# Kernel optimization log

Measured on AMD Instinct MI355X. Metric: run time of the kernel, lower is better.

Reference implementation:

```python
"""Two-layer bidirectional hybrid encoder trunk (parallel gated branches).

Inputs: x (BATCH, SEQ, D_MODEL) float32 plus learned parameters (per-layer tensors stacked on a leading DEPTH axis).
Output: (BATCH, SEQ, D_MODEL).

16 learned meta tokens are prepended (positions 0..15). Each layer: RMSNorm -> one combined input projection whose
columns feed three parallel token mixers plus their SiLU gate paths plus the per-branch sigmoid merge gates:
  A) Hyena order-2 gated two-sided long convolution (implicit filters, FFT convolution, width-3 short convs)
  B) FNet Fourier mixing: real part of the 2-D DFT over (positions, group channels), 4 channel groups
  C) 2-D neighbourhood attention on the 64-wide token grid (min(8,ROWS) x 16 window, 2-D relative bias)
     plus the 16 meta tokens as always-visible keys
Each branch output * SiLU(gate) -> projection to D_MODEL -> * sigmoid(merge gate) -> sum -> output projection -> residual.
A final RMSNorm is applied and the meta tokens are dropped.
"""
import math
import numpy as np
import jax
import jax.numpy as jnp
from jax import lax

D_MODEL = 2048
BATCH = 1
SEQ = 16384
DEPTH = 2

N_META = 16
GRID_W = 64
C_HY = 1024
HY_ORDER = 2
HY_EMB = 33
HY_HID = 64
SHORT_K = 3
C_FN = 1024
FN_GROUPS = 4
C_NA = 1024
NA_HEADS = 16
NA_HEAD_DIM = C_NA // NA_HEADS
NA_KH_MAX = 8
NA_KW = 16
NA_QB = 16
NA_KU = 32
N_BRANCH = 3
EPS = 1e-6
NEG_INF = -1e30
SPLIT_SIZES = ((HY_ORDER + 1) * C_HY, C_HY, C_FN, C_FN, 3 * C_NA, C_NA, N_BRANCH * D_MODEL)
N_IN = sum(SPLIT_SIZES)


def rmsnorm(x, g):
    xf = x.astype(jnp.float32)
    y = xf * lax.rsqrt(jnp.mean(xf * xf, axis=-1, keepdims=True) + EPS)
    return (y * g.astype(jnp.float32)).astype(x.dtype)


def short_conv(x, w, b):
    L = x.shape[1]
    p = SHORT_K // 2
    xp = jnp.pad(x, ((0, 0), (p, p), (0, 0)))
    y = xp[:, 0:L] * w[0]
    for j in range(1, SHORT_K):
        y = y + xp[:, j:j + L] * w[j]
    return y + b


def hyena_filters(L, w1, b1, w2, b2, w3, b3, w4, freq, decay):
    f32 = jnp.float32
    t = jnp.linspace(0.0, 1.0, L, dtype=f32)[:, None]
    bands = (HY_EMB - 1) // 2
    w = 2.0 * math.pi * jnp.arange(L, dtype=f32)[:, None] / L
    f = jnp.linspace(1e-4, bands - 1, bands, dtype=f32)[None, :]
    z = jnp.concatenate([t, jnp.cos(f * w), -jnp.sin(f * w)], axis=-1)
    fr = freq.astype(f32)
    h = jnp.sin(fr * (z @ w1.astype(f32) + b1.astype(f32)))
    h = jnp.sin(fr * (h @ w2.astype(f32) + b2.astype(f32)))
    h = jnp.sin(fr * (h @ w3.astype(f32) + b3.astype(f32)))
    h = (h @ w4.astype(f32)).reshape(L, HY_ORDER, 2, C_HY)
    h = h * jnp.exp(-t[:, :, None, None] * jnp.abs(decay.astype(f32)))
    hf = h[:, :, 0]
    hb = h[:, :, 1]
    k = jnp.concatenate([hf, jnp.zeros((1, HY_ORDER, C_HY), f32), hb[1:][::-1]], axis=0)
    return jnp.fft.rfft(k, axis=0)


def fftconv(v, kf, skip):
    L = v.shape[1]
    vf = jnp.fft.rfft(v.astype(jnp.float32), n=2 * L, axis=1)
    y = jnp.fft.irfft(vf * kf[None], n=2 * L, axis=1)[:, :L]
    return y + v.astype(jnp.float32) * skip.astype(jnp.float32)


def hyena_mixer(u, x1, x2, kf, skip):
    z = fftconv(u, kf[:, 0], skip[0])
    z = x1.astype(jnp.float32) * z
    z = fftconv(z, kf[:, 1], skip[1])
    z = x2.astype(jnp.float32) * z
    return z.astype(u.dtype)


def fourier_mixer(xb):
    B, L, C = xb.shape
    xg = xb.astype(jnp.float32).reshape(B, L, FN_GROUPS, C // FN_GROUPS)
    y = jnp.fft.fft2(xg, axes=(1, 3), norm='ortho').real
    return y.reshape(B, L, C).astype(xb.dtype)


def na_tables(rows):
    kh = min(NA_KH_MAX, rows)
    rs = np.clip(np.arange(rows) - kh // 2, 0, rows - kh)
    cs = np.clip(np.arange(GRID_W) - NA_KW // 2, 0, GRID_W - NA_KW)
    ncb = GRID_W // NA_QB
    cu = np.clip(np.arange(ncb) * NA_QB - NA_KW // 2, 0, GRID_W - NA_KU)
    col_idx = cu[:, None] + np.arange(NA_KU)[None, :]
    qcol = np.arange(ncb)[:, None] * NA_QB + np.arange(NA_QB)[None, :]
    kcol = col_idx[:, None, :]
    qcs = cs[qcol][:, :, None]
    mask = (kcol >= qcs) & (kcol < qcs + NA_KW)
    dc_idx = np.clip(kcol - qcol[:, :, None] + NA_KW - 1, 0, 2 * NA_KW - 2)
    return kh, rs, col_idx, mask, dc_idx


def neighborhood_attention(q, k, v, rpb, meta_bias):
    B, Lt, _ = q.shape
    n = Lt - N_META
    rows = n // GRID_W
    kh, rs, col_idx, mask, dc_idx = na_tables(rows)
    H, dh = NA_HEADS, NA_HEAD_DIM
    scale = dh ** -0.5
    f32 = jnp.float32

    def heads(t):
        return t.reshape(B, Lt, H, dh).transpose(0, 2, 1, 3)

    qh, kh_, vh = heads(q), heads(k), heads(v)
    q_m, k_m, v_m = qh[:, :, :N_META], kh_[:, :, :N_META], vh[:, :, :N_META]

    def grid(t):
        return t[:, :, N_META:].reshape(B, H, rows, GRID_W, dh)

    q_g, k_g, v_g = grid(qh), grid(kh_), grid(vh)
    mb = meta_bias.astype(f32)
    rpb32 = rpb.astype(f32)

    s_m = jnp.einsum('bhqd,bhmd->bhqm', q_m, k_m).astype(f32) * scale + mb[None, :, None, :]
    o_m = jnp.einsum('bhqm,bhmd->bhqd', jax.nn.softmax(s_m, axis=-1).astype(v.dtype), v_m)

    ncb = GRID_W // NA_QB

    def row(args):
        q_r, r, r0 = args
        kb = lax.dynamic_slice_in_dim(k_g, r0, kh, axis=2)[:, :, :, col_idx]
        vb = lax.dynamic_slice_in_dim(v_g, r0, kh, axis=2)[:, :, :, col_idx]
        qb = q_r.reshape(B, H, ncb, NA_QB, dh)
        s_g = jnp.einsum('bhnqd,bhrnkd->bhnqrk', qb, kb).astype(f32) * scale
        dr = r0 + jnp.arange(kh, dtype=jnp.int32) - r + (NA_KH_MAX - 1)
        bias = jnp.take(rpb32, dr, axis=1)[:, :, dc_idx]
        s_g = s_g + bias.transpose(0, 2, 3, 1, 4)[None]
        s_g = jnp.where(mask[:, :, None, :], s_g, NEG_INF)
        s_x = jnp.einsum('bhnqd,bhmd->bhnqm', qb, k_m).astype(f32) * scale + mb[None, :, None, None, :]
        s = jnp.concatenate([s_g.reshape(B, H, ncb, NA_QB, kh * NA_KU), s_x], axis=-1)
        p = jax.nn.softmax(s, axis=-1).astype(v.dtype)
        p_g = p[..., :kh * NA_KU].reshape(B, H, ncb, NA_QB, kh, NA_KU)
        p_x = p[..., kh * NA_KU:]
        o = jnp.einsum('bhnqrk,bhrnkd->bhnqd', p_g, vb) + jnp.einsum('bhnqm,bhmd->bhnqd', p_x, v_m)
        return o.reshape(B, H, GRID_W, dh)

    o_rows = lax.map(row, (jnp.moveaxis(q_g, 2, 0), jnp.arange(rows, dtype=jnp.int32),
                           jnp.asarray(rs, dtype=jnp.int32)))
    o_g = jnp.moveaxis(o_rows, 0, 2).reshape(B, H, n, dh)
    o = jnp.concatenate([o_m, o_g], axis=2)
    return o.transpose(0, 2, 1, 3).reshape(B, Lt, C_NA)


def mixer_layer(h, norm_g, w_in, conv_w, conv_b, w1, b1, w2, b2, w3, b3, w4, freq, decay, skip,
                rpb, meta_bias, w_a, w_b, w_c, w_out):
    L = h.shape[1]
    xn = rmsnorm(h, norm_g)
    z = xn @ w_in
    idx = [int(i) for i in np.cumsum(SPLIT_SIZES)[:-1]]
    hy_in, hy_gate, fn_in, fn_gate, qkv, na_gate, merge = jnp.split(z, idx, axis=-1)
    hy_in = short_conv(hy_in, conv_w, conv_b)
    u, x1, x2 = jnp.split(hy_in, HY_ORDER + 1, axis=-1)
    kf = hyena_filters(L, w1, b1, w2, b2, w3, b3, w4, freq, decay)
    y_a = hyena_mixer(u, x1, x2, kf, skip) * jax.nn.silu(hy_gate)
    y_b = fourier_mixer(fn_in) * jax.nn.silu(fn_gate)
    q, k, v = jnp.split(qkv, 3, axis=-1)
    y_c = neighborhood_attention(q, k, v, rpb, meta_bias) * jax.nn.silu(na_gate)
    g_a, g_b, g_c = jnp.split(jax.nn.sigmoid(merge), N_BRANCH, axis=-1)
    m = g_a * (y_a @ w_a) + g_b * (y_b @ w_b) + g_c * (y_c @ w_c)
    return h + m @ w_out


def setup_inputs(seed: int = 0) -> dict:
    key = jax.random.key(seed)
    ks = jax.random.split(key, 24)

    def nrm(k, shape, std):
        return std * jax.random.normal(k, shape, jnp.float32)

    L = SEQ + N_META
    decay0 = jnp.linspace(math.log(1e-2) / 1.5, math.log(1e-2) / 0.3, C_HY, dtype=jnp.float32)
    return {
        'x': nrm(ks[0], (BATCH, SEQ, D_MODEL), 1.0),
        'meta_tokens': nrm(ks[1], (N_META, D_MODEL), 1.0),
        'norm_g': 1.0 + nrm(ks[2], (DEPTH, D_MODEL), 0.02),
        'w_in': nrm(ks[3], (DEPTH, D_MODEL, N_IN), D_MODEL ** -0.5),
        'hy_conv_w': nrm(ks[4], (DEPTH, SHORT_K, (HY_ORDER + 1) * C_HY), SHORT_K ** -0.5),
        'hy_conv_b': nrm(ks[5], (DEPTH, (HY_ORDER + 1) * C_HY), 0.02),
        'hy_flt_w1': nrm(ks[6], (DEPTH, HY_EMB, HY_HID), HY_EMB ** -0.5),
        'hy_flt_b1': nrm(ks[7], (DEPTH, HY_HID), 0.1),
        'hy_flt_w2': nrm(ks[8], (DEPTH, HY_HID, HY_HID), HY_HID ** -0.5),
        'hy_flt_b2': nrm(ks[9], (DEPTH, HY_HID), 0.1),
        'hy_flt_w3': nrm(ks[10], (DEPTH, HY_HID, HY_HID), HY_HID ** -0.5),
        'hy_flt_b3': nrm(ks[11], (DEPTH, HY_HID), 0.1),
        'hy_flt_w4': nrm(ks[12], (DEPTH, HY_HID, HY_ORDER * 2 * C_HY), 0.5 * L ** -0.5),
        'hy_flt_freq': 1.0 + nrm(ks[13], (DEPTH, HY_HID), 0.1),
        'hy_decay': jnp.broadcast_to(decay0, (DEPTH, HY_ORDER, 2, C_HY)) + nrm(ks[14], (DEPTH, HY_ORDER, 2, C_HY), 0.1),
        'hy_skip': nrm(ks[15], (DEPTH, HY_ORDER, C_HY), 0.5),
        'na_rpb': nrm(ks[16], (DEPTH, NA_HEADS, 2 * NA_KH_MAX - 1, 2 * NA_KW - 1), 0.1),
        'na_meta_bias': nrm(ks[17], (DEPTH, NA_HEADS, N_META), 0.1),
        'w_branch_a': nrm(ks[18], (DEPTH, C_HY, D_MODEL), C_HY ** -0.5),
        'w_branch_b': nrm(ks[19], (DEPTH, C_FN, D_MODEL), C_FN ** -0.5),
        'w_branch_c': nrm(ks[20], (DEPTH, C_NA, D_MODEL), C_NA ** -0.5),
        'w_out': nrm(ks[21], (DEPTH, D_MODEL, D_MODEL), D_MODEL ** -0.5),
        'final_g': 1.0 + nrm(ks[22], (D_MODEL,), 0.02),
    }


def reference(x, meta_tokens, norm_g, w_in, hy_conv_w, hy_conv_b, hy_flt_w1, hy_flt_b1, hy_flt_w2,
              hy_flt_b2, hy_flt_w3, hy_flt_b3, hy_flt_w4, hy_flt_freq, hy_decay, hy_skip, na_rpb,
              na_meta_bias, w_branch_a, w_branch_b, w_branch_c, w_out, final_g):
    B = x.shape[0]
    meta = jnp.broadcast_to(meta_tokens[None].astype(x.dtype), (B, N_META, D_MODEL))
    h = jnp.concatenate([meta, x], axis=1)
    for i in range(DEPTH):
        h = mixer_layer(h, norm_g[i], w_in[i], hy_conv_w[i], hy_conv_b[i],
                        hy_flt_w1[i], hy_flt_b1[i], hy_flt_w2[i], hy_flt_b2[i], hy_flt_w3[i], hy_flt_b3[i],
                        hy_flt_w4[i], hy_flt_freq[i], hy_decay[i], hy_skip[i],
                        na_rpb[i], na_meta_bias[i], w_branch_a[i], w_branch_b[i], w_branch_c[i], w_out[i])
    return rmsnorm(h, final_g)[:, N_META:]
```

## Files before the change

kernel.hip:

```cpp
#include <hip/hip_runtime.h>
#include <hip/hip_cooperative_groups.h>
#include <cstdio>
namespace cg = cooperative_groups;

#define LAS __attribute__((address_space(3)))
typedef unsigned short bf16_t;
typedef short bf16x8 __attribute__((ext_vector_type(8)));
typedef float f32x4 __attribute__((ext_vector_type(4)));
typedef unsigned u32x4 __attribute__((ext_vector_type(4)));
typedef unsigned u32x2 __attribute__((ext_vector_type(2)));

constexpr int L_TOK = 16400, LP = 16640, DM = 2048, NIN = 16384, NMETA = 16, NMAIN = 16384;
constexpr int FN1 = 164, FN2 = 100, FN1P = 192, PROWS = FN2 * FN1P;
constexpr int NTHREADS = 512, LDS_BYTES = 155648;

constexpr size_t SZ_H = (size_t)LP * DM * 4, SZ_XN = (size_t)LP * DM * 2, SZ_XNP = (size_t)PROWS * DM * 2;
constexpr size_t OFF_H = 0;
constexpr size_t OFF_XN = OFF_H + SZ_H;
constexpr size_t OFF_XNP = OFF_XN + SZ_XN;
constexpr size_t OFF_A1 = OFF_XN;
constexpr size_t SZ_A1 = (size_t)FN1 * 1024 * 2 * 128 * 2;
constexpr size_t OFF_HYOUT = OFF_A1 + SZ_A1;
constexpr size_t SZ_HYOUT = (size_t)1024 * LP * 2;
static_assert(OFF_HYOUT + SZ_HYOUT <= OFF_XNP + SZ_XNP, "alias overflow");
constexpr size_t OFF_WT = OFF_XNP + SZ_XNP;
constexpr size_t OFF_WEFF = OFF_WT + (size_t)NIN * DM * 2;
constexpr size_t OFF_WA = OFF_WEFF + (size_t)2048 * 2048 * 2;
constexpr size_t SZ_WBR = (size_t)2048 * 1024 * 2;
constexpr size_t OFF_WO = OFF_WA + 3 * SZ_WBR;
constexpr size_t OFF_HYIN = OFF_WO + (size_t)2048 * 2048 * 2;
constexpr size_t OFF_GATE = OFF_HYIN + (size_t)3072 * LP * 2;
constexpr size_t SZ_GATE = (size_t)LP * 1024 * 2;
constexpr size_t OFF_QKV = OFF_GATE + 3 * SZ_GATE;
constexpr size_t OFF_MERGE = OFF_QKV + (size_t)LP * 3072 * 2;
constexpr size_t OFF_ZT = OFF_MERGE + (size_t)LP * 6144 * 2;
constexpr size_t SZ_ZT = (size_t)2048 * PROWS * 2;
constexpr size_t OFF_M = OFF_ZT;
static_assert(SZ_XN <= SZ_ZT, "alias overflow");
constexpr size_t OFF_FA = OFF_ZT + SZ_ZT;
constexpr size_t OFF_FB = OFF_FA + (size_t)512 * 384 * 2;
constexpr size_t OFF_H3 = OFF_FB + (size_t)FN1 * 256 * 256 * 2;
constexpr size_t WS_END = OFF_H3 + (size_t)2 * L_TOK * 64 * 4;
constexpr size_t HS_HEO = 0, HS_CORR = 131328, HS_Z2 = HS_CORR + 65536, HS_G2F = HS_Z2 + 65792, HS_G2B = HS_G2F + 65792, HS_STRIDE = HS_G2B + 65792;
static_assert(HS_STRIDE * 256 <= (size_t)NMAIN * DM * 4, "scratch overflow");

struct Params {
    const float* x; const float* meta; const float* norm_g; const float* w_in; const float* conv_w; const float* conv_b;
    const float* f_w1; const float* f_b1; const float* f_w2; const float* f_b2; const float* f_w3; const float* f_b3; const float* f_w4;
    const float* f_freq; const float* decay; const float* skip; const float* rpb; const float* meta_bias;
    const float* w_a; const float* w_b; const float* w_c; const float* w_out; const float* final_g;
    float* out; unsigned char* ws;
};

__device__ __forceinline__ int opaque_tid() { int t = threadIdx.x; asm volatile("" : "+v"(t)); return t; }
__device__ __forceinline__ float bf2f(bf16_t b) { return __uint_as_float(((unsigned)b) << 16); }
__device__ __forceinline__ bf16_t f2bf(float f) { unsigned u = __float_as_uint(f); u += 0x7FFFu + ((u >> 16) & 1u); return (bf16_t)(u >> 16); }
__device__ __forceinline__ unsigned cvt_pk_bf16(float lo, float hi) { unsigned r; asm volatile("v_cvt_pk_bf16_f32 %0, %1, %2" : "=v"(r) : "v"(lo), "v"(hi)); return r; }
__device__ __forceinline__ float lo_bf(unsigned u) { return __uint_as_float(u << 16); }
__device__ __forceinline__ float hi_bf(unsigned u) { return __uint_as_float(u & 0xffff0000u); }
__device__ __forceinline__ float silu_f(float v) { return v * __builtin_amdgcn_rcpf(1.0f + __expf(-v)); }
__device__ __forceinline__ float sigm_f(float v) { return __builtin_amdgcn_rcpf(1.0f + __expf(-v)); }
__device__ __forceinline__ float wave_sum(float v) {
#pragma unroll
    for (int o = 32; o >= 1; o >>= 1) v += __shfl_xor(v, o);
    return v;
}

namespace pg8 {
constexpr int BM = 256, BK = 64, HALF = 128, HTB = HALF * BK * 2, STAGE_BYTES = 8 * HTB;
__device__ __forceinline__ int lds_byte(int r, int c) { const int st = (r >> 4) * 2 + (c >> 5), rr = r & 15, cc = c & 31, ob = rr * 64 + cc * 2; return st * 1024 + (ob ^ (((ob >> 9) & 1) << 5)); }
__device__ __forceinline__ void stage_rc(int b, int& R, int& C) { const int st = b / 1024, sb = b % 1024, swz = sb ^ (((sb >> 9) & 1) << 5); R = (st >> 1) * 16 + swz / 64; C = (st & 1) * 32 + (swz % 64) / 2; }
__device__ __forceinline__ int perm32(int rho) { const int n = rho >> 4, i = rho & 15; return 8 * (i >> 2) + 4 * n + (i & 3); }

struct Unit { int pm, pn, aux; size_t offA, offB; };
struct Gemm { const char* base; int lda, ldb, nt, ksplit; long jumpA, jumpB; };

__device__ __forceinline__ void tile_map(int wgid, int nM, int nN, int& pm, int& pn) {
    const int nwg = nM * nN;
    { const int q = nwg / 8, r = nwg % 8, xcd = wgid % 8, off = wgid / 8; wgid = (xcd < r ? xcd * (q + 1) : r * (q + 1) + (xcd - r) * q) + off; }
    const int nig = 8 * nN, gid = wgid / nig, fm = gid * 8, gsz = (nM - fm) < 8 ? (nM - fm) : 8;
    pm = fm + ((wgid % nig) % gsz); pn = (wgid % nig) / gsz;
}

template <class Epi, class Sched>
__device__ __forceinline__ void gemm_phase(LAS unsigned char* lds, const Gemm g, const Sched& S, const Epi& E) {
    const int tid = opaque_tid(), wid = __builtin_amdgcn_readfirstlane(tid >> 6), lane = tid & 63, wr = wid >> 2, wc = wid & 3, fr = lane & 15, fq = lane >> 4;
    const int nt = g.nt;
    unsigned voffA[2], voffB[2];
#pragma unroll
    for (int i = 0; i < 2; ++i) { int R, C; stage_rc(tid * 16 + i * 8192, R, C); const int Rb = (R & ~31) + perm32(R & 31);
        voffA[i] = (unsigned)(R * g.lda + C) * 2u; voffB[i] = (unsigned)(Rb * g.ldb + C) * 2u; }
    const size_t kstep = (size_t)(BK * 2);
    const size_t hstepA = (size_t)HALF * g.lda * 2, hstepB = (size_t)HALF * g.ldb * 2;
    const unsigned ldsw = (unsigned)wid * 1024u;
    const int aoff = lds_byte(wr * 64 + fr, fq * 8), boff = lds_byte(wc * 32 + fr, fq * 8);
#define PG8_KA(p, t) ((p) + (size_t)(t) * kstep + ((t) >= g.ksplit ? g.jumpA : 0l))
#define PG8_KB(p, t) ((p) + (size_t)(t) * kstep + ((t) >= g.ksplit ? g.jumpB : 0l))
#define PG8_SA(b, h) (((b) * 2 + (h)) * HTB)
#define PG8_SB(b, h) ((4 + (b) * 2 + (h)) * HTB)
#define PG8_STAGE(bufoff, gbase, voff) do { _Pragma("unroll") for (int _i = 0; _i < 2; ++_i) \
        __builtin_amdgcn_global_load_lds((const unsigned*)((const char*)(gbase) + (voff)[_i]), (LAS unsigned*)(lds + (bufoff) + ldsw + _i * 8192), 16, 0, 0); } while (0)
#define PG8_LDA(dst, b, h) do { _Pragma("unroll") for (int m = 0; m < 4; ++m) _Pragma("unroll") for (int k = 0; k < 2; ++k) dst[m][k] = *(const LAS bf16x8*)(lds + PG8_SA(b, h) + aoff + m * 2048 + k * 1024); } while (0)
#define PG8_LDB(dst, b, h) do { _Pragma("unroll") for (int n = 0; n < 2; ++n) _Pragma("unroll") for (int k = 0; k < 2; ++k) dst[n][k] = *(const LAS bf16x8*)(lds + PG8_SB(b, h) + boff + n * 2048 + k * 1024); } while (0)
#define PG8_MMA(ai, bj, At, Bt) do { __builtin_amdgcn_s_setprio(1); _Pragma("unroll") for (int m = 0; m < 4; ++m) _Pragma("unroll") for (int n = 0; n < 2; ++n) _Pragma("unroll") for (int k = 0; k < 2; ++k) \
        acc[ai][bj][m][n] = __builtin_amdgcn_mfma_f32_16x16x32_bf16(Bt[n][k], At[m][k], acc[ai][bj][m][n], 0, 0, 0); __builtin_amdgcn_s_setprio(0); } while (0)
#define PG8_WAIT_V(n) asm volatile("s_waitcnt vmcnt(" #n ")" ::: "memory")
#define PG8_WAIT_L(n) asm volatile("s_waitcnt lgkmcnt(" #n ")" ::: "memory")
#define PG8_BAR __builtin_amdgcn_s_barrier()
#define PG8_SCHED __builtin_amdgcn_sched_barrier(0)
    Unit cur, nxt; int ui = 0;
    if (!S.next(0, cur)) return;
    f32x4 acc[2][2][4][2];
#pragma unroll
    for (int a = 0; a < 2; ++a)
#pragma unroll
        for (int b = 0; b < 2; ++b)
#pragma unroll
            for (int m = 0; m < 4; ++m)
#pragma unroll
                for (int n = 0; n < 2; ++n) acc[a][b][m][n] = (f32x4){0.f, 0.f, 0.f, 0.f};
    bf16x8 At[4][2], B0[2][2], B1[2][2];
    const char* cA = g.base + cur.offA; const char* cB = g.base + cur.offB;
    PG8_STAGE(PG8_SB(0, 0), cB, voffB); PG8_STAGE(PG8_SA(0, 0), cA, voffA); PG8_STAGE(PG8_SB(0, 1), cB + hstepB, voffB); PG8_STAGE(PG8_SA(0, 1), cA + hstepA, voffA);
    if (wr == 1) PG8_BAR;
    PG8_WAIT_V(4); PG8_BAR;
    PG8_STAGE(PG8_SB(1, 0), PG8_KB(cB, 1), voffB); PG8_STAGE(PG8_SA(1, 0), PG8_KA(cA, 1), voffA); PG8_STAGE(PG8_SB(1, 1), PG8_KB(cB, 1) + hstepB, voffB);
    PG8_WAIT_V(6); PG8_BAR;
    for (;;) {
        const bool has_next = S.next(ui + 1, nxt);
        const char* nA = has_next ? g.base + nxt.offA : cA; const char* nB = has_next ? g.base + nxt.offB : cB;
        for (int t = 0; t < nt; t += 2) {
            const bool last = (t == nt - 2);
            const char* a1 = PG8_KA(cA, t + 1);
            const char* a2 = last ? nA : PG8_KA(cA, t + 2); const char* b2 = last ? nB : PG8_KB(cB, t + 2);
            const char* a3 = last ? PG8_KA(nA, 1) : PG8_KA(cA, t + 3); const char* b3 = last ? PG8_KB(nB, 1) : PG8_KB(cB, t + 3);
            PG8_LDB(B0, 0, 0); PG8_SCHED; PG8_LDA(At, 0, 0); PG8_STAGE(PG8_SA(1, 1), a1 + hstepA, voffA);
            PG8_WAIT_L(8); PG8_BAR; PG8_WAIT_L(0); PG8_MMA(0, 0, At, B0); PG8_BAR; PG8_SCHED;
            PG8_LDB(B1, 0, 1); PG8_STAGE(PG8_SB(0, 0), b2, voffB);
            PG8_BAR; PG8_WAIT_L(0); PG8_MMA(0, 1, At, B1); PG8_BAR;
            PG8_LDA(At, 0, 1); PG8_STAGE(PG8_SA(0, 0), a2, voffA);
            PG8_BAR; PG8_WAIT_L(0); PG8_MMA(1, 0, At, B0); PG8_BAR; PG8_SCHED;
            PG8_STAGE(PG8_SB(0, 1), b2 + hstepB, voffB);
            PG8_WAIT_V(6); PG8_BAR; PG8_MMA(1, 1, At, B1); PG8_BAR;
            PG8_LDB(B0, 1, 0); PG8_SCHED; PG8_LDA(At, 1, 0); PG8_STAGE(PG8_SA(0, 1), a2 + hstepA, voffA);
            PG8_WAIT_L(8); PG8_BAR; PG8_WAIT_L(0); PG8_MMA(0, 0, At, B0); PG8_BAR; PG8_SCHED;
            PG8_LDB(B1, 1, 1); PG8_STAGE(PG8_SB(1, 0), b3, voffB);
            PG8_BAR; PG8_WAIT_L(0); PG8_MMA(0, 1, At, B1); PG8_BAR;
            PG8_LDA(At, 1, 1); PG8_STAGE(PG8_SA(1, 0), a3, voffA);
            PG8_BAR; PG8_WAIT_L(0); PG8_MMA(1, 0, At, B0); PG8_BAR; PG8_SCHED;
            PG8_STAGE(PG8_SB(1, 1), b3 + hstepB, voffB);
            PG8_WAIT_V(6); PG8_BAR; PG8_MMA(1, 1, At, B1); PG8_BAR;
        }
        E(acc, cur, wr, wc, fr, fq);
        if (!has_next) break;
#pragma unroll
        for (int a = 0; a < 2; ++a)
#pragma unroll
            for (int b = 0; b < 2; ++b)
#pragma unroll
                for (int m = 0; m < 4; ++m)
#pragma unroll
                    for (int n = 0; n < 2; ++n) acc[a][b][m][n] = (f32x4){0.f, 0.f, 0.f, 0.f};
        cur = nxt; cA = nA; cB = nB; ++ui;
    }
    PG8_WAIT_V(0);
    if (wr == 0) PG8_BAR;
    PG8_BAR;
#undef PG8_KA
#undef PG8_KB
#undef PG8_SA
#undef PG8_SB
#undef PG8_STAGE
#undef PG8_LDA
#undef PG8_LDB
#undef PG8_MMA
#undef PG8_WAIT_V
#undef PG8_WAIT_L
#undef PG8_BAR
#undef PG8_SCHED
}
}
using pg8::Unit; using pg8::Gemm;
#define ACC_T const f32x4 (&acc)[2][2][4][2]

enum { K_TOK = 0, K_HYIN = 1, K_F0 = 2, K_FNA = 3, K_FNB = 4, K_BR = 5, K_OUT = 6, K_IN = 7 };
struct SchedAny {
    int kind, G, c;
    __device__ __forceinline__ bool next(int i, Unit& u) const {
        const long Lx = (long)i * G + c;
        switch (kind) {
        case K_IN: {
            if (Lx < 3120) { int pn; pg8::tile_map((int)Lx, 65, 48, u.pm, pn); u.pn = pn < 4 ? 12 + pn : 16 + pn; u.aux = K_TOK;
                u.offA = OFF_XN + (size_t)u.pm * 256 * DM * 2; u.offB = OFF_WT + (size_t)u.pn * 256 * DM * 2; return true; }
            if (Lx < 3900) { pg8::tile_map((int)Lx - 3120, 12, 65, u.pm, u.pn); u.aux = K_HYIN;
                u.offA = OFF_WT + (size_t)u.pm * 256 * DM * 2; u.offB = OFF_XN + (size_t)u.pn * 256 * DM * 2; return true; }
            if (Lx < 4500) { pg8::tile_map((int)Lx - 3900, 8, 75, u.pm, u.pn); u.aux = K_F0;
                u.offA = OFF_WEFF + (size_t)u.pm * 256 * DM * 2; u.offB = OFF_XNP + (size_t)u.pn * 256 * DM * 2; return true; }
            return false; }
        case K_TOK: {
            if (Lx >= 65l * 48) return false; int pn; pg8::tile_map((int)Lx, 65, 48, u.pm, pn); u.pn = pn < 4 ? 12 + pn : 16 + pn; u.aux = 0;
            u.offA = OFF_XN + (size_t)u.pm * 256 * DM * 2; u.offB = OFF_WT + (size_t)u.pn * 256 * DM * 2; return true; }
        case K_HYIN: {
            if (Lx >= 12l * 65) return false; pg8::tile_map((int)Lx, 12, 65, u.pm, u.pn); u.aux = 0;
            u.offA = OFF_WT + (size_t)u.pm * 256 * DM * 2; u.offB = OFF_XN + (size_t)u.pn * 256 * DM * 2; return true; }
        case K_F0: {
            if (Lx >= 8l * 75) return false; pg8::tile_map((int)Lx, 8, 75, u.pm, u.pn); u.aux = 0;
            u.offA = OFF_WEFF + (size_t)u.pm * 256 * DM * 2; u.offB = OFF_XNP + (size_t)u.pn * 256 * DM * 2; return true; }
        case K_FNA: {
            if (Lx >= 2l * 400) return false; pg8::tile_map((int)Lx, 2, 400, u.pm, u.pn); u.aux = 0;
            u.offA = OFF_FA + (size_t)u.pm * 256 * 384 * 2; u.offB = OFF_ZT + (size_t)u.pn * 256 * FN1P * 2; return true; }
        case K_FNB: {
            if (Lx >= 164l * 4) return false; u.aux = (int)(Lx >> 2); u.pm = 0; u.pn = (int)(Lx & 3);
            u.offA = OFF_FB + (size_t)u.aux * 256 * 256 * 2; u.offB = OFF_A1 + (size_t)u.aux * 1024 * 256 * 2 + (size_t)u.pn * 256 * 256 * 2; return true; }
        case K_BR: {
            const int T = (i / 3) * G + c; if (T >= 64 * 8) return false; const int br = i % 3; pg8::tile_map(T, 64, 8, u.pm, u.pn); u.aux = br;
            u.offA = OFF_GATE + (size_t)br * SZ_GATE + (size_t)u.pm * 256 * 1024 * 2; u.offB = OFF_WA + (size_t)br * SZ_WBR + (size_t)u.pn * 256 * 1024 * 2; return true; }
        default: {
            if (Lx >= 64l * 8) return false; pg8::tile_map((int)Lx, 64, 8, u.pm, u.pn); u.aux = 0;
            u.offA = OFF_M + (size_t)u.pm * 256 * DM * 2; u.offB = OFF_WO + (size_t)u.pn * 256 * DM * 2; return true; }
        }
    }
};
#define ROWFENCE asm volatile("" ::: "memory")
#define HARDFENCE do { asm volatile("" ::: "memory"); __builtin_amdgcn_sched_barrier(0); } while (0)
struct EpiAny {
    int kind; unsigned char* ws; int layer; const float* xin; const float* metain;
    __device__ __forceinline__ void operator()(ACC_T, const Unit& u, int wr, int wc, int fr, int fq) const {
        const int rl0 = wr * 64 + fr, cl0 = wc * 32 + 8 * fq;
        const int ek = kind == K_IN ? u.aux : kind;
        if (ek == K_TOK) {
            const int t = u.pn; unsigned char* dst; unsigned ld; int c0, act;
            if (t < 16)      { dst = ws + OFF_GATE;               ld = 1024; c0 = (t - 12) * 256; act = 1; }
            else if (t < 24) { dst = ws + OFF_GATE + SZ_GATE;     ld = 1024; c0 = (t - 20) * 256; act = 1; }
            else if (t < 36) { dst = ws + OFF_QKV;                ld = 3072; c0 = (t - 24) * 256; act = 0; }
            else if (t < 40) { dst = ws + OFF_GATE + 2 * SZ_GATE; ld = 1024; c0 = (t - 36) * 256; act = 1; }
            else             { dst = ws + OFF_MERGE;              ld = 6144; c0 = (t - 40) * 256; act = 2; }
#pragma unroll
            for (int ai = 0; ai < 2; ++ai)
#pragma unroll
                for (int m = 0; m < 4; ++m) { const unsigned row = (unsigned)(u.pm * 256 + ai * 128 + m * 16 + rl0);
#pragma unroll
                    for (int bj = 0; bj < 2; ++bj) { const unsigned off = (row * ld + (unsigned)(c0 + bj * 128 + cl0)) * 2u; f32x4 v0 = acc[ai][bj][m][0], v1 = acc[ai][bj][m][1];
                        if (act == 1) {
#pragma unroll
                            for (int j = 0; j < 4; ++j) { v0[j] = silu_f(v0[j]); v1[j] = silu_f(v1[j]); } }
                        else if (act == 2) {
#pragma unroll
                            for (int j = 0; j < 4; ++j) { v0[j] = sigm_f(v0[j]); v1[j] = sigm_f(v1[j]); } }
                        u32x4 w; w.x = cvt_pk_bf16(v0[0], v0[1]); w.y = cvt_pk_bf16(v0[2], v0[3]); w.z = cvt_pk_bf16(v1[0], v1[1]); w.w = cvt_pk_bf16(v1[2], v1[3]);
                        *(u32x4*)(dst + off) = w; }
                    ROWFENCE; }
        } else if (ek == K_HYIN || ek == K_F0) {
            unsigned char* dst = ws + (ek == K_HYIN ? OFF_HYIN : OFF_ZT); const unsigned ld = ek == K_HYIN ? LP : PROWS;
#pragma unroll
            for (int ai = 0; ai < 2; ++ai)
#pragma unroll
                for (int m = 0; m < 4; ++m) { const unsigned row = (unsigned)(u.pm * 256 + ai * 128 + m * 16 + rl0);
#pragma unroll
                    for (int bj = 0; bj < 2; ++bj) { const unsigned off = (row * ld + (unsigned)(u.pn * 256 + bj * 128 + cl0)) * 2u; const f32x4 v0 = acc[ai][bj][m][0], v1 = acc[ai][bj][m][1];
                        u32x4 w; w.x = cvt_pk_bf16(v0[0], v0[1]); w.y = cvt_pk_bf16(v0[2], v0[3]); w.z = cvt_pk_bf16(v1[0], v1[1]); w.w = cvt_pk_bf16(v1[2], v1[3]);
                        *(u32x4*)(dst + off) = w; }
                    ROWFENCE; }
        } else if (ek == K_FNA) {
            unsigned char* dst = ws + OFF_A1;
#pragma unroll
            for (int ai = 0; ai < 2; ++ai)
#pragma unroll
                for (int m = 0; m < 4; ++m) { const int k1 = ai * 128 + m * 16 + rl0;
                    if (k1 < FN1) {
#pragma unroll
                        for (int bj = 0; bj < 2; ++bj)
#pragma unroll
                            for (int n = 0; n < 2; ++n) { const int col = u.pn * 256 + bj * 128 + cl0 + 4 * n; const int ch = col / FN2, l2 = col - ch * FN2; const f32x4 v = acc[ai][bj][m][n];
                                u32x2 w; w.x = cvt_pk_bf16(v[0], v[1]); w.y = cvt_pk_bf16(v[2], v[3]);
                                *(u32x2*)(dst + ((unsigned)((k1 * 1024 + ch) * 2 + u.pm) * 128u + (unsigned)l2) * 2u) = w; } }
                    ROWFENCE; }
        } else if (ek == K_FNB) {
            unsigned char* dst = ws + OFF_GATE + SZ_GATE; const float scale = 1.0f / sqrtf((float)L_TOK * 256.0f);
#pragma unroll
            for (int ai = 0; ai < 2; ++ai)
#pragma unroll
                for (int m = 0; m < 4; ++m) { const int k2 = ai * 128 + m * 16 + rl0;
                    if (k2 < FN2) { const unsigned row = (unsigned)(u.aux + FN1 * k2);
#pragma unroll
                        for (int bj = 0; bj < 2; ++bj) { const unsigned off = (row * 1024u + (unsigned)(u.pn * 256 + bj * 128 + cl0)) * 2u; const u32x4 g = *(const u32x4*)(dst + off);
                            const f32x4 v0 = acc[ai][bj][m][0] * scale, v1 = acc[ai][bj][m][1] * scale;
                            u32x4 w; w.x = cvt_pk_bf16(v0[0] * lo_bf(g.x), v0[1] * hi_bf(g.x)); w.y = cvt_pk_bf16(v0[2] * lo_bf(g.y), v0[3] * hi_bf(g.y));
                            w.z = cvt_pk_bf16(v1[0] * lo_bf(g.z), v1[1] * hi_bf(g.z)); w.w = cvt_pk_bf16(v1[2] * lo_bf(g.w), v1[3] * hi_bf(g.w));
                            *(u32x4*)(dst + off) = w; } }
                    ROWFENCE; }
        } else if (ek == K_BR) {
            unsigned char* dst = ws + OFF_M; const unsigned char* mg = ws + OFF_MERGE; const int br = u.aux;
#pragma unroll
            for (int ai = 0; ai < 2; ++ai) { u32x4 gq[4][2], oq[4][2];
#pragma unroll
                for (int m = 0; m < 4; ++m) { const unsigned row = (unsigned)(u.pm * 256 + ai * 128 + m * 16 + rl0);
#pragma unroll
                    for (int bj = 0; bj < 2; ++bj) { const unsigned col = (unsigned)(u.pn * 256 + bj * 128 + cl0);
                        gq[m][bj] = *(const u32x4*)(mg + (row * 6144u + (unsigned)br * 2048u + col) * 2u);
                        if (br > 0) oq[m][bj] = *(const u32x4*)(dst + (row * (unsigned)DM + col) * 2u); else oq[m][bj] = (u32x4){0u, 0u, 0u, 0u}; } }
#pragma unroll
                for (int m = 0; m < 4; ++m) { const unsigned row = (unsigned)(u.pm * 256 + ai * 128 + m * 16 + rl0);
#pragma unroll
                    for (int bj = 0; bj < 2; ++bj) { const unsigned col = (unsigned)(u.pn * 256 + bj * 128 + cl0); const unsigned off = (row * (unsigned)DM + col) * 2u;
                        const u32x4 g = gq[m][bj], o = oq[m][bj]; const f32x4 v0 = acc[ai][bj][m][0], v1 = acc[ai][bj][m][1];
                        const float r0 = v0[0] * lo_bf(g.x) + lo_bf(o.x), r1 = v0[1] * hi_bf(g.x) + hi_bf(o.x), r2 = v0[2] * lo_bf(g.y) + lo_bf(o.y), r3 = v0[3] * hi_bf(g.y) + hi_bf(o.y);
                        const float r4 = v1[0] * lo_bf(g.z) + lo_bf(o.z), r5 = v1[1] * hi_bf(g.z) + hi_bf(o.z), r6 = v1[2] * lo_bf(g.w) + lo_bf(o.w), r7 = v1[3] * hi_bf(g.w) + hi_bf(o.w);
                        u32x4 w; w.x = cvt_pk_bf16(r0, r1); w.y = cvt_pk_bf16(r2, r3); w.z = cvt_pk_bf16(r4, r5); w.w = cvt_pk_bf16(r6, r7);
                        *(u32x4*)(dst + off) = w; } }
                ROWFENCE; }
        } else {
            unsigned char* dst = ws + OFF_H;
#pragma unroll
            for (int ai = 0; ai < 2; ++ai) { f32x4 oq[4][2][2];
#pragma unroll
                for (int m = 0; m < 4; ++m) { const unsigned row = (unsigned)(u.pm * 256 + ai * 128 + m * 16 + rl0);
                    const float* srow = layer == 0 ? (row < (unsigned)NMETA ? metain + (size_t)row * DM : xin + (size_t)(row - NMETA) * DM) : (const float*)(dst + (size_t)row * DM * 4);
#pragma unroll
                    for (int bj = 0; bj < 2; ++bj) { const unsigned col = (unsigned)(u.pn * 256 + bj * 128 + cl0); oq[m][bj][0] = *(const f32x4*)(srow + col); oq[m][bj][1] = *(const f32x4*)(srow + col + 4); } }
#pragma unroll
                for (int m = 0; m < 4; ++m) { const unsigned row = (unsigned)(u.pm * 256 + ai * 128 + m * 16 + rl0);
#pragma unroll
                    for (int bj = 0; bj < 2; ++bj) { const unsigned off = (row * (unsigned)DM + (unsigned)(u.pn * 256 + bj * 128 + cl0)) * 4u;
                        *(f32x4*)(dst + off) = oq[m][bj][0] + acc[ai][bj][m][0]; *(f32x4*)(dst + off + 16) = oq[m][bj][1] + acc[ai][bj][m][1]; } }
                ROWFENCE; }
        }
    }
};

__device__ void phase_prep0(const Params& p, unsigned char* smem) {
    const int tid = opaque_tid(), bid = blockIdx.x, G = gridDim.x;
    const size_t gtid = (size_t)bid * NTHREADS + tid, gstride = (size_t)G * NTHREADS;
    { bf16_t* fa = (bf16_t*)(p.ws + OFF_FA);
      for (size_t i = gtid; i < (size_t)512 * 384; i += gstride) { const int row = (int)(i / 384), col = (int)(i % 384); const int po = row >> 8, k1 = row & 255, pi = col / 192, l1 = col % 192; float v = 0.f;
          if (k1 < FN1 && l1 < FN1) { const int r = (k1 * l1) % FN1; const float a = 2.0f * (float)r / (float)FN1; const float cs = cospif(a), sn = sinpif(a);
              v = (po == 0) ? (pi == 0 ? cs : sn) : (pi == 0 ? -sn : cs); }
          fa[i] = f2bf(v); } }
    { bf16_t* fb = (bf16_t*)(p.ws + OFF_FB);
      for (size_t i = gtid; i < (size_t)FN1 * 65536; i += gstride) { const int k1 = (int)(i >> 16), k2 = (int)((i >> 8) & 255), kk = (int)(i & 255), part = kk >> 7, l2 = kk & 127; float v = 0.f;
          if (k2 < FN2 && l2 < FN2) { const int lp = k1 + FN1 * k2; const int r = (l2 * lp) % L_TOK; const float a = 2.0f * (float)r / (float)L_TOK; v = part == 0 ? cospif(a) : sinpif(a); }
          fb[i] = f2bf(v); } }
    { float* w1s = (float*)smem;
      float* w2s = w1s + 33 * 64;
      float* w3s = w2s + 64 * 64;
      const int lane = tid & 63, wv = tid >> 6;
      for (int layer = 0; layer < 2; ++layer) {
          __syncthreads();
          for (int i = tid; i < 33 * 64; i += NTHREADS) w1s[i] = p.f_w1[layer * 33 * 64 + i];
          for (int i = tid; i < 64 * 64; i += NTHREADS) { w2s[i] = p.f_w2[layer * 4096 + i]; w3s[i] = p.f_w3[layer * 4096 + i]; }
          __syncthreads();
          const float b1 = p.f_b1[layer * 64 + lane], b2 = p.f_b2[layer * 64 + lane], b3 = p.f_b3[layer * 64 + lane], fr = p.f_freq[layer * 64 + lane];
          bf16_t* h3 = (bf16_t*)(p.ws + OFF_H3) + (size_t)layer * L_TOK * 64;
          for (int lag = bid * 8 + wv; lag < L_TOK; lag += G * 8) {
              const float tt = (float)lag / (float)(L_TOK - 1); const float w = 6.283185307179586f * (float)lag / (float)L_TOK;
              float z = 0.f;
              if (lane == 0) z = tt;
              else if (lane < 33) { const int j = (lane - 1) & 15; const float f = 1e-4f + (float)j * ((15.0f - 1e-4f) / 15.0f); const float a = f * w; z = lane < 17 ? cosf(a) : -sinf(a); }
              float a1 = b1;
#pragma unroll 3
              for (int i = 0; i < 33; ++i) a1 += __shfl(z, i) * w1s[i * 64 + lane];
              const float h1 = sinf(fr * a1);
              float a2 = b2;
#pragma unroll 8
              for (int i = 0; i < 64; ++i) a2 += __shfl(h1, i) * w2s[i * 64 + lane];
              const float h2 = sinf(fr * a2);
              float a3 = b3;
#pragma unroll 8
              for (int i = 0; i < 64; ++i) a3 += __shfl(h2, i) * w3s[i * 64 + lane];
              h3[(size_t)lag * 64 + lane] = f2bf(sinf(fr * a3));
          }
      }
      __syncthreads(); }
}

__device__ __forceinline__ void convert_tile(const float* src, int K, int N, bf16_t* dst, int kt, int nt_, float* tile  ) {
    const int tid = opaque_tid();
    __syncthreads();
#pragma unroll
    for (int ps = 0; ps < 2; ++ps) { const int kl = ps * 32 + (tid >> 4), n4 = (tid & 15) * 4;
        const f32x4 v = *(const f32x4*)(src + (size_t)(kt * 64 + kl) * N + nt_ * 64 + n4);
        tile[kl * 65 + n4] = v[0]; tile[kl * 65 + n4 + 1] = v[1]; tile[kl * 65 + n4 + 2] = v[2]; tile[kl * 65 + n4 + 3] = v[3]; }
    __syncthreads();
    const int nl = tid >> 3, k8 = (tid & 7) * 8;
    u32x4 w; w.x = cvt_pk_bf16(tile[(k8 + 0) * 65 + nl], tile[(k8 + 1) * 65 + nl]); w.y = cvt_pk_bf16(tile[(k8 + 2) * 65 + nl], tile[(k8 + 3) * 65 + nl]);
    w.z = cvt_pk_bf16(tile[(k8 + 4) * 65 + nl], tile[(k8 + 5) * 65 + nl]); w.w = cvt_pk_bf16(tile[(k8 + 6) * 65 + nl], tile[(k8 + 7) * 65 + nl]);
    *(u32x4*)(dst + (size_t)(nt_ * 64 + nl) * K + kt * 64 + k8) = w;
}

__device__ void phase_p1(const Params& p, int layer, unsigned char* smem) {
    const int tid = opaque_tid(), bid = blockIdx.x, G = gridDim.x;
    float* tile = (float*)smem;
    { const float* win = p.w_in + (size_t)layer * DM * NIN;
      for (int t = bid; t < 32 * 256; t += G) convert_tile(win, DM, NIN, (bf16_t*)(p.ws + OFF_WT), t & 31, t >> 5, tile);
      for (int br = 0; br < 3; ++br) { const float* wsrc = (br == 0 ? p.w_a : br == 1 ? p.w_b : p.w_c) + (size_t)layer * 1024 * DM;
          for (int t = bid; t < 16 * 32; t += G) convert_tile(wsrc, 1024, DM, (bf16_t*)(p.ws + OFF_WA + br * SZ_WBR), t & 15, t >> 4, tile); }
      const float* wo = p.w_out + (size_t)layer * DM * DM;
      for (int t = bid; t < 32 * 32; t += G) convert_tile(wo, DM, DM, (bf16_t*)(p.ws + OFF_WO), t & 31, t >> 5, tile);
      __syncthreads(); }
    { float* tileT = (float*)smem;
      float* ctab = tileT + 256 * 32;
      float* stab = ctab + 256;
      const float* win = p.w_in + (size_t)layer * DM * NIN;
      for (int t = bid; t < 256; t += G) { const int g = t >> 6, k0 = (t & 63) * 32;
          __syncthreads();
          if (tid < 256) { const float a = 2.0f * (float)tid / 256.0f; ctab[tid] = cospif(a); stab[tid] = sinpif(a); }
#pragma unroll
          for (int ps = 0; ps < 4; ++ps) { const int idx = ps * NTHREADS + tid; const int kl = idx >> 6, c4 = (idx & 63) * 4;
              const f32x4 v = *(const f32x4*)(win + (size_t)(k0 + kl) * NIN + 4096 + g * 256 + c4);
              tileT[(c4 + 0) * 32 + kl] = v[0]; tileT[(c4 + 1) * 32 + kl] = v[1]; tileT[(c4 + 2) * 32 + kl] = v[2]; tileT[(c4 + 3) * 32 + kl] = v[3]; }
          __syncthreads();
          const int cp = tid & 255, part = tid >> 8;
          float acc[32];
#pragma unroll
          for (int k = 0; k < 32; ++k) acc[k] = 0.f;
          for (int c = 0; c < 256; ++c) { const int r = (c * cp) & 255; const float tw = part == 0 ? ctab[r] : -stab[r];
#pragma unroll
              for (int k4 = 0; k4 < 8; ++k4) { const f32x4 v = *(const f32x4*)(tileT + c * 32 + k4 * 4); acc[k4 * 4 + 0] += v[0] * tw; acc[k4 * 4 + 1] += v[1] * tw; acc[k4 * 4 + 2] += v[2] * tw; acc[k4 * 4 + 3] += v[3] * tw; } }
          bf16_t* dst = (bf16_t*)(p.ws + OFF_WEFF) + (size_t)(part * 1024 + g * 256 + cp) * DM + k0;
#pragma unroll
          for (int k8 = 0; k8 < 4; ++k8) { u32x4 w; w.x = cvt_pk_bf16(acc[k8 * 8 + 0], acc[k8 * 8 + 1]); w.y = cvt_pk_bf16(acc[k8 * 8 + 2], acc[k8 * 8 + 3]); w.z = cvt_pk_bf16(acc[k8 * 8 + 4], acc[k8 * 8 + 5]); w.w = cvt_pk_bf16(acc[k8 * 8 + 6], acc[k8 * 8 + 7]);
              *(u32x4*)(dst + k8 * 8) = w; } }
      __syncthreads(); }
    { const int lane = tid & 63, wv = tid >> 6; const float* h = (const float*)(p.ws + OFF_H); const float* gam = p.norm_g + layer * DM;
      bf16_t* xn = (bf16_t*)(p.ws + OFF_XN); bf16_t* xnp = (bf16_t*)(p.ws + OFF_XNP);
      for (int l = bid * 8 + wv; l < LP; l += G * 8) {
          if (l < L_TOK) { const f32x4* row = (const f32x4*)(layer == 0 ? (l < NMETA ? p.meta + (size_t)l * DM : p.x + (size_t)(l - NMETA) * DM) : h + (size_t)l * DM); f32x4 v[8]; float ss = 0.f;
#pragma unroll
              for (int i = 0; i < 8; ++i) { v[i] = row[i * 64 + lane]; ss += v[i][0] * v[i][0] + v[i][1] * v[i][1] + v[i][2] * v[i][2] + v[i][3] * v[i][3]; }
              ss = wave_sum(ss); const float inv = rsqrtf(ss * (1.0f / DM) + 1e-6f);
              const int l1 = l / FN2, l2 = l - l1 * FN2; const size_t pr = (size_t)l2 * FN1P + l1;
#pragma unroll
              for (int i = 0; i < 8; ++i) { const f32x4 gg = ((const f32x4*)gam)[i * 64 + lane]; u32x2 w; w.x = cvt_pk_bf16(v[i][0] * inv * gg[0], v[i][1] * inv * gg[1]); w.y = cvt_pk_bf16(v[i][2] * inv * gg[2], v[i][3] * inv * gg[3]);
                  *(u32x2*)(xn + (size_t)l * DM + (i * 64 + lane) * 4) = w; *(u32x2*)(xnp + pr * DM + (i * 64 + lane) * 4) = w; } }
          else { const u32x2 z = (u32x2){0u, 0u};
#pragma unroll
              for (int i = 0; i < 8; ++i) *(u32x2*)(xn + (size_t)l * DM + (i * 64 + lane) * 4) = z; } }
      for (int idx = bid * 8 + wv; idx < FN2 * (FN1P - FN1); idx += G * 8) { const int l2 = idx / (FN1P - FN1), l1 = FN1 + idx % (FN1P - FN1); const size_t pr = (size_t)l2 * FN1P + l1; const u32x2 z = (u32x2){0u, 0u};
#pragma unroll
          for (int i = 0; i < 8; ++i) *(u32x2*)(xnp + pr * DM + (i * 64 + lane) * 4) = z; } }
}

__device__ void na_phase(const Params& p, int layer, unsigned char* smem) {
    const int tid = opaque_tid(), wv = tid >> 6, lane = tid & 63, l15 = lane & 15, quad = lane >> 4;
    const int G = gridDim.x;
    const bf16_t* qkv = (const bf16_t*)(p.ws + OFF_QKV);
    unsigned char* sK = smem;
    bf16_t* sVT = (bf16_t*)(smem + 76032);
    float* sRPB = (float*)(smem + 144640);
    float* sMB = (float*)(smem + 146512);
    const int cb = wv & 3, hf = wv >> 2, c = cb * 16 + l15;
    const int cu = cb == 0 ? 0 : (cb == 1 ? 8 : (cb == 2 ? 24 : 32)), cs = min(max(c - 8, 0), 48);
    u32x4 pk[8], pv[8], pmk = (u32x4){0u, 0u, 0u, 0u}, pmv = (u32x4){0u, 0u, 0u, 0u}; bf16x8 pq0, pq1; float prp = 0.f;
#define NA_LOADS(U) do { const int r_ = (U) >> 4, hd_ = (U) & 15, r0_ = min(max(r_ - 4, 0), 248); \
        _Pragma("unroll") for (int ps = 0; ps < 8; ++ps) { const int tok = ps * 64 + (tid >> 3), ch = tid & 7; const size_t g = (size_t)(NMETA + r0_ * 64 + tok) * 3072 + hd_ * 64 + ch * 8; \
            pk[ps] = *(const u32x4*)(qkv + g + 1024); pv[ps] = *(const u32x4*)(qkv + g + 2048); } \
        if (tid < 128) { const size_t g = (size_t)(tid >> 3) * 3072 + hd_ * 64 + (tid & 7) * 8; pmk = *(const u32x4*)(qkv + g + 1024); pmv = *(const u32x4*)(qkv + g + 2048); } \
        { const bf16_t* qp = qkv + (size_t)(NMETA + r_ * 64 + c) * 3072 + hd_ * 64 + quad * 8; pq0 = *(const bf16x8*)qp; pq1 = *(const bf16x8*)(qp + 32); } \
        if (tid < 465) prp = p.rpb[(size_t)(layer * 16 + hd_) * 465 + tid]; else if (tid >= 480 && tid < 496) prp = p.meta_bias[(layer * 16 + hd_) * 16 + tid - 480]; } while (0)
    int u = blockIdx.x;
    if (u < 4096) NA_LOADS(u);
    for (; u < 4096; u += G) {
        const int r = u >> 4, hd = u & 15, r0 = min(max(r - 4, 0), 248);
        __syncthreads();
#pragma unroll
        for (int ps = 0; ps < 8; ++ps) { const int tok = ps * 64 + (tid >> 3), ch = tid & 7; const u32x4 vv = pv[ps];
            *(u32x4*)(sK + tok * 144 + ch * 16) = pk[ps];
            bf16_t* vt = sVT + (ch * 8) * 536 + tok;
            vt[0] = (bf16_t)vv.x; vt[536] = (bf16_t)(vv.x >> 16); vt[2 * 536] = (bf16_t)vv.y; vt[3 * 536] = (bf16_t)(vv.y >> 16);
            vt[4 * 536] = (bf16_t)vv.z; vt[5 * 536] = (bf16_t)(vv.z >> 16); vt[6 * 536] = (bf16_t)vv.w; vt[7 * 536] = (bf16_t)(vv.w >> 16); }
        if (tid < 128) { const int tok = tid >> 3, ch = tid & 7; const u32x4 vv = pmv;
            *(u32x4*)(sK + (512 + tok) * 144 + ch * 16) = pmk;
            bf16_t* vt = sVT + (ch * 8) * 536 + 512 + tok;
            vt[0] = (bf16_t)vv.x; vt[536] = (bf16_t)(vv.x >> 16); vt[2 * 536] = (bf16_t)vv.y; vt[3 * 536] = (bf16_t)(vv.y >> 16);
            vt[4 * 536] = (bf16_t)vv.z; vt[5 * 536] = (bf16_t)(vv.z >> 16); vt[6 * 536] = (bf16_t)vv.w; vt[7 * 536] = (bf16_t)(vv.w >> 16); }
        if (tid < 465) sRPB[tid] = prp; else if (tid >= 480 && tid < 496) sMB[tid - 480] = prp;
        const bf16x8 bq0 = pq0, bq1 = pq1;
        { const int un = u + G; if (un < 4096) NA_LOADS(un); }
        __syncthreads();
        bf16_t* yc = (bf16_t*)(p.ws + OFF_GATE + 2 * SZ_GATE);
        float gatev[4][4];
        if (hf == 0) {
#pragma unroll
            for (int rr = 0; rr < 4; ++rr)
#pragma unroll
                for (int dt = 0; dt < 4; ++dt) gatev[rr][dt] = bf2f(yc[(size_t)(NMETA + r * 64 + cb * 16 + quad * 4 + rr) * 1024 + hd * 64 + l15 + dt * 16]); }
        float sc[9][4];
#pragma unroll
        for (int ti = 0; ti < 9; ++ti) { const int j = 4 * hf + (ti >> 1), tt = ti & 1; const int slot0 = ti < 8 ? j * 64 + cu + tt * 16 : 512;
            const unsigned char* kp = sK + (slot0 + l15) * 144 + quad * 16;
            const bf16x8 a0 = *(const bf16x8*)kp, a1 = *(const bf16x8*)(kp + 64);
            f32x4 acc = (f32x4){0.f, 0.f, 0.f, 0.f};
            acc = __builtin_amdgcn_mfma_f32_16x16x32_bf16(a0, bq0, acc, 0, 0, 0); acc = __builtin_amdgcn_mfma_f32_16x16x32_bf16(a1, bq1, acc, 0, 0, 0);
            if (ti < 8) { const float* rp = sRPB + (r0 + j - r + 7) * 31 + (15 - c);
#pragma unroll
                for (int rr = 0; rr < 4; ++rr) { const int kc = cu + tt * 16 + quad * 4 + rr; const bool ok = kc >= cs && kc < cs + 16; const int kcc = ok ? kc : cs;
                    sc[ti][rr] = ok ? acc[rr] * 0.125f + rp[kcc] : -1.0e30f; } }
            else {
#pragma unroll
                for (int rr = 0; rr < 4; ++rr) sc[ti][rr] = hf == 0 ? acc[rr] * 0.125f + sMB[quad * 4 + rr] : -1.0e30f; } }
        float mx = -1.0e30f;
#pragma unroll
        for (int ti = 0; ti < 9; ++ti)
#pragma unroll
            for (int rr = 0; rr < 4; ++rr) mx = fmaxf(mx, sc[ti][rr]);
        mx = fmaxf(mx, __shfl_xor(mx, 16)); mx = fmaxf(mx, __shfl_xor(mx, 32));
        float lsum = 0.f;
#pragma unroll
        for (int ti = 0; ti < 9; ++ti)
#pragma unroll
            for (int rr = 0; rr < 4; ++rr) { sc[ti][rr] = __expf(sc[ti][rr] - mx); lsum += sc[ti][rr]; }
        lsum += __shfl_xor(lsum, 16); lsum += __shfl_xor(lsum, 32);
        f32x4 oacc[4];
#pragma unroll
        for (int dt = 0; dt < 4; ++dt) oacc[dt] = (f32x4){0.f, 0.f, 0.f, 0.f};
#pragma unroll
        for (int ks = 0; ks < 5; ++ks) { const int tA = 2 * ks, tB = 2 * ks + 1;
            const int jA = 4 * hf + (tA >> 1); const int slotA = tA < 8 ? jA * 64 + cu + (tA & 1) * 16 : 512; const int slotB = ks < 4 ? (4 * hf + (tB >> 1)) * 64 + cu + 16 : 512;
            u32x4 pa; pa.x = cvt_pk_bf16(sc[tA][0], sc[tA][1]); pa.y = cvt_pk_bf16(sc[tA][2], sc[tA][3]);
            if (ks < 4) { pa.z = cvt_pk_bf16(sc[tA + 1 < 9 ? tA + 1 : 8][0], sc[tA + 1 < 9 ? tA + 1 : 8][1]); pa.w = cvt_pk_bf16(sc[tA + 1 < 9 ? tA + 1 : 8][2], sc[tA + 1 < 9 ? tA + 1 : 8][3]); } else { pa.z = 0u; pa.w = 0u; }
            const bf16x8 af = __builtin_bit_cast(bf16x8, pa);
#pragma unroll
            for (int dt = 0; dt < 4; ++dt) { const bf16_t* vr = sVT + (dt * 16 + l15) * 536 + quad * 4;
                const u32x2 lo = *(const u32x2*)(vr + slotA), hi = *(const u32x2*)(vr + slotB);
                const u32x4 bb = (u32x4){lo.x, lo.y, hi.x, hi.y};
                oacc[dt] = __builtin_amdgcn_mfma_f32_16x16x32_bf16(af, __builtin_bit_cast(bf16x8, bb), oacc[dt], 0, 0, 0); } }
        __syncthreads();
        float* part = (float*)smem + cb * 1056;
        if (hf == 1) {
#pragma unroll
            for (int dt = 0; dt < 4; ++dt)
#pragma unroll
                for (int rr = 0; rr < 4; ++rr) part[(quad * 4 + rr) * 64 + dt * 16 + l15] = oacc[dt][rr];
            if (quad == 0) { part[1024 + l15] = mx; part[1040 + l15] = lsum; } }
        __syncthreads();
        if (hf == 0) {
#pragma unroll
            for (int rr = 0; rr < 4; ++rr) { const int qy = quad * 4 + rr; const float m0 = __shfl(mx, qy), l0 = __shfl(lsum, qy); const float m1 = part[1024 + qy], l1 = part[1040 + qy];
                const float M = fmaxf(m0, m1), f0 = __expf(m0 - M), f1 = __expf(m1 - M); const float inv = 1.0f / (f0 * l0 + f1 * l1);
                bf16_t* gp = yc + (size_t)(NMETA + r * 64 + cb * 16 + qy) * 1024 + hd * 64 + l15;
#pragma unroll
                for (int dt = 0; dt < 4; ++dt) { const float o = (f0 * oacc[dt][rr] + f1 * part[qy * 64 + dt * 16 + l15]) * inv; gp[dt * 16] = f2bf(o * gatev[rr][dt]); } } }
    }
#undef NA_LOADS
}
__device__ void na_meta_unit(const Params& p, int layer) {
    const int tid = opaque_tid();
    if (tid < 256) { const int hd = tid >> 4, qi = tid & 15; const bf16_t* qkv = (const bf16_t*)(p.ws + OFF_QKV);
        float q[64];
        { const u32x4* qp = (const u32x4*)(qkv + (size_t)qi * 3072 + hd * 64);
#pragma unroll
          for (int i = 0; i < 8; ++i) { const u32x4 v = qp[i]; q[i * 8 + 0] = lo_bf(v.x) * 0.125f; q[i * 8 + 1] = hi_bf(v.x) * 0.125f; q[i * 8 + 2] = lo_bf(v.y) * 0.125f; q[i * 8 + 3] = hi_bf(v.y) * 0.125f;
              q[i * 8 + 4] = lo_bf(v.z) * 0.125f; q[i * 8 + 5] = hi_bf(v.z) * 0.125f; q[i * 8 + 6] = lo_bf(v.w) * 0.125f; q[i * 8 + 7] = hi_bf(v.w) * 0.125f; } }
        float o[64];
#pragma unroll
        for (int i = 0; i < 64; ++i) o[i] = 0.f;
        float mx = -3.0e38f, lsum = 0.f;
#pragma unroll 1
        for (int m = 0; m < 16; ++m) { const u32x4* kp = (const u32x4*)(qkv + (size_t)m * 3072 + 1024 + hd * 64); const u32x4* vp = (const u32x4*)(qkv + (size_t)m * 3072 + 2048 + hd * 64);
            float d0 = 0.f, d1 = 0.f;
#pragma unroll
            for (int e = 0; e < 8; ++e) { const u32x4 v = kp[e];
                d0 += q[e * 8 + 0] * lo_bf(v.x) + q[e * 8 + 2] * lo_bf(v.y) + q[e * 8 + 4] * lo_bf(v.z) + q[e * 8 + 6] * lo_bf(v.w);
                d1 += q[e * 8 + 1] * hi_bf(v.x) + q[e * 8 + 3] * hi_bf(v.y) + q[e * 8 + 5] * hi_bf(v.z) + q[e * 8 + 7] * hi_bf(v.w); }
            const float sc = d0 + d1 + p.meta_bias[(layer * 16 + hd) * 16 + m]; const float mnew = fmaxf(mx, sc); const float alpha = __expf(mx - mnew), pi = __expf(sc - mnew);
            lsum = lsum * alpha + pi; mx = mnew;
#pragma unroll
            for (int e = 0; e < 8; ++e) { const u32x4 v = vp[e];
                o[e * 8 + 0] = o[e * 8 + 0] * alpha + pi * lo_bf(v.x); o[e * 8 + 1] = o[e * 8 + 1] * alpha + pi * hi_bf(v.x); o[e * 8 + 2] = o[e * 8 + 2] * alpha + pi * lo_bf(v.y); o[e * 8 + 3] = o[e * 8 + 3] * alpha + pi * hi_bf(v.y);
                o[e * 8 + 4] = o[e * 8 + 4] * alpha + pi * lo_bf(v.z); o[e * 8 + 5] = o[e * 8 + 5] * alpha + pi * hi_bf(v.z); o[e * 8 + 6] = o[e * 8 + 6] * alpha + pi * lo_bf(v.w); o[e * 8 + 7] = o[e * 8 + 7] * alpha + pi * hi_bf(v.w); } }
        const float inv = 1.0f / lsum; u32x4* gp = (u32x4*)((bf16_t*)(p.ws + OFF_GATE + 2 * SZ_GATE) + (size_t)qi * 1024 + hd * 64);
#pragma unroll
        for (int e = 0; e < 8; ++e) { const u32x4 g = gp[e]; u32x4 w;
            w.x = cvt_pk_bf16(o[e * 8 + 0] * inv * lo_bf(g.x), o[e * 8 + 1] * inv * hi_bf(g.x)); w.y = cvt_pk_bf16(o[e * 8 + 2] * inv * lo_bf(g.y), o[e * 8 + 3] * inv * hi_bf(g.y));
            w.z = cvt_pk_bf16(o[e * 8 + 4] * inv * lo_bf(g.z), o[e * 8 + 5] * inv * hi_bf(g.z)); w.w = cvt_pk_bf16(o[e * 8 + 6] * inv * lo_bf(g.w), o[e * 8 + 7] * inv * hi_bf(g.w));
            gp[e] = w; } }
}

__device__ __forceinline__ unsigned rev4_14(unsigned k) { unsigned r = __brev(k) >> 18; return ((r & 0x1555u) << 1) | ((r >> 1) & 0x1555u); }
__device__ __forceinline__ float2 cmul(float2 a, float2 b) { return make_float2(a.x * b.x - a.y * b.y, a.x * b.y + a.y * b.x); }
#define PADI(i) ((i) + ((i) >> 4))
#define CFF(n) cff[2 * PADI((n) >> 1) + ((n) & 1)]
__device__ __forceinline__ void hw_sincos(float rev, float& sn, float& cs) { sn = __builtin_amdgcn_sinf(rev); cs = __builtin_amdgcn_cosf(rev); }
__device__ __forceinline__ float c16(int k) { const float t[10] = {1.0f, 0.9238795325f, 0.7071067812f, 0.3826834324f, 0.0f, -0.3826834324f, -0.7071067812f, -0.9238795325f, -1.0f, -0.9238795325f}; return t[k]; }
__device__ __forceinline__ float s16(int k) { const float t[10] = {0.0f, 0.3826834324f, 0.7071067812f, 0.9238795325f, 1.0f, 0.9238795325f, 0.7071067812f, 0.3826834324f, 0.0f, -0.3826834324f}; return t[k]; }
__device__ __forceinline__ float2 cadd(float2 a, float2 b) { return make_float2(a.x + b.x, a.y + b.y); }
__device__ __forceinline__ float2 csub(float2 a, float2 b) { return make_float2(a.x - b.x, a.y - b.y); }
template <int SGN> __device__ __forceinline__ void bf4(float2& a0, float2& a1, float2& a2, float2& a3) {
    const float2 t0 = cadd(a0, a2), t1 = csub(a0, a2), t2 = cadd(a1, a3), d = csub(a1, a3);
    const float2 t3 = SGN < 0 ? make_float2(d.y, -d.x) : make_float2(-d.y, d.x);
    a0 = cadd(t0, t2); a1 = cadd(t1, t3); a2 = csub(t0, t2); a3 = csub(t1, t3);
}
template <int S> __device__ __forceinline__ void r16_fwd_pass(float2* a) {
    constexpr int Q = S / 4;
    for (int u = opaque_tid(); u < 1024; u += NTHREADS) { const int j = u & (Q - 1); const int base = ((u - j) << 4) + j;
        float2 x[4][4];
#pragma unroll
        for (int aa = 0; aa < 4; ++aa)
#pragma unroll
            for (int bb = 0; bb < 4; ++bb) x[aa][bb] = a[PADI(base + aa * S + bb * Q)];
        float sn, cs; hw_sincos((float)j / (float)(4 * S), sn, cs); const float2 wb0 = make_float2(cs, -sn);
#pragma unroll
        for (int bb = 0; bb < 4; ++bb) { const float2 w1 = bb == 0 ? wb0 : cmul(wb0, make_float2(c16(bb), -s16(bb))); const float2 w2 = cmul(w1, w1), w3 = cmul(w2, w1);
            bf4<-1>(x[0][bb], x[1][bb], x[2][bb], x[3][bb]); x[1][bb] = cmul(x[1][bb], w1); x[2][bb] = cmul(x[2][bb], w2); x[3][bb] = cmul(x[3][bb], w3); }
        hw_sincos((float)j / (float)S, sn, cs); const float2 v1 = make_float2(cs, -sn), v2 = cmul(v1, v1), v3 = cmul(v2, v1);
#pragma unroll
        for (int aa = 0; aa < 4; ++aa) { bf4<-1>(x[aa][0], x[aa][1], x[aa][2], x[aa][3]); x[aa][1] = cmul(x[aa][1], v1); x[aa][2] = cmul(x[aa][2], v2); x[aa][3] = cmul(x[aa][3], v3); }
#pragma unroll
        for (int aa = 0; aa < 4; ++aa)
#pragma unroll
            for (int bb = 0; bb < 4; ++bb) a[PADI(base + aa * S + bb * Q)] = x[aa][bb]; }
    __syncthreads();
}
template <int S> __device__ __forceinline__ void r16_inv_pass(float2* a) {
    constexpr int Q = S / 4;
    for (int u = opaque_tid(); u < 1024; u += NTHREADS) { const int j = u & (Q - 1); const int base = ((u - j) << 4) + j;
        float2 x[4][4];
#pragma unroll
        for (int aa = 0; aa < 4; ++aa)
#pragma unroll
            for (int bb = 0; bb < 4; ++bb) x[aa][bb] = a[PADI(base + aa * S + bb * Q)];
        float sn, cs; hw_sincos((float)j / (float)S, sn, cs); const float2 v1 = make_float2(cs, sn), v2 = cmul(v1, v1), v3 = cmul(v2, v1);
#pragma unroll
        for (int aa = 0; aa < 4; ++aa) { x[aa][1] = cmul(x[aa][1], v1); x[aa][2] = cmul(x[aa][2], v2); x[aa][3] = cmul(x[aa][3], v3); bf4<1>(x[aa][0], x[aa][1], x[aa][2], x[aa][3]); }
        hw_sincos((float)j / (float)(4 * S), sn, cs); const float2 wb0 = make_float2(cs, sn);
#pragma unroll
        for (int bb = 0; bb < 4; ++bb) { const float2 w1 = bb == 0 ? wb0 : cmul(wb0, make_float2(c16(bb), s16(bb))); const float2 w2 = cmul(w1, w1), w3 = cmul(w2, w1);
            x[1][bb] = cmul(x[1][bb], w1); x[2][bb] = cmul(x[2][bb], w2); x[3][bb] = cmul(x[3][bb], w3); bf4<1>(x[0][bb], x[1][bb], x[2][bb], x[3][bb]); }
#pragma unroll
        for (int aa = 0; aa < 4; ++aa)
#pragma unroll
            for (int bb = 0; bb < 4; ++bb) a[PADI(base + aa * S + bb * Q)] = x[aa][bb]; }
    __syncthreads();
}
__device__ void fft_fwd(float2* a) {
    r16_fwd_pass<4096>(a);
    r16_fwd_pass<256>(a);
    { const int span = 16;
        for (int b = opaque_tid(); b < 4096; b += NTHREADS) { const int j = b & (span - 1); const int base = ((b - j) << 2) + j;
            const int i0 = PADI(base), i1 = PADI(base + span), i2 = PADI(base + 2 * span), i3 = PADI(base + 3 * span);
            float2 a0 = a[i0], a1 = a[i1], a2 = a[i2], a3 = a[i3];
            const float2 w1 = make_float2(c16(0) * 0.f + __builtin_amdgcn_cosf((float)j * (1.0f / 64.0f)), -__builtin_amdgcn_sinf((float)j * (1.0f / 64.0f))), w2 = cmul(w1, w1), w3 = cmul(w2, w1);
            bf4<-1>(a0, a1, a2, a3);
            a[i0] = a0; a[i1] = cmul(a1, w1); a[i2] = cmul(a2, w2); a[i3] = cmul(a3, w3); }
        __syncthreads(); }
    for (int blk = opaque_tid(); blk < 1024; blk += NTHREADS) { float2* pb = a + blk * 17; float2 x[16];
#pragma unroll
        for (int e = 0; e < 16; ++e) x[e] = pb[e];
#pragma unroll
        for (int j = 0; j < 4; ++j) { bf4<-1>(x[j], x[j + 4], x[j + 8], x[j + 12]);
            x[j + 4] = cmul(x[j + 4], make_float2(c16(j), -s16(j))); x[j + 8] = cmul(x[j + 8], make_float2(c16(2 * j), -s16(2 * j))); x[j + 12] = cmul(x[j + 12], make_float2(c16(3 * j), -s16(3 * j))); }
#pragma unroll
        for (int g = 0; g < 4; ++g) bf4<-1>(x[4 * g], x[4 * g + 1], x[4 * g + 2], x[4 * g + 3]);
#pragma unroll
        for (int e = 0; e < 16; ++e) pb[e] = x[e]; }
    __syncthreads();
}
__device__ void fft_inv(float2* a) {
    for (int blk = opaque_tid(); blk < 1024; blk += NTHREADS) { float2* pb = a + blk * 17; float2 x[16];
#pragma unroll
        for (int e = 0; e < 16; ++e) x[e] = pb[e];
#pragma unroll
        for (int g = 0; g < 4; ++g) bf4<1>(x[4 * g], x[4 * g + 1], x[4 * g + 2], x[4 * g + 3]);
#pragma unroll
        for (int j = 0; j < 4; ++j) { x[j + 4] = cmul(x[j + 4], make_float2(c16(j), s16(j))); x[j + 8] = cmul(x[j + 8], make_float2(c16(2 * j), s16(2 * j))); x[j + 12] = cmul(x[j + 12], make_float2(c16(3 * j), s16(3 * j)));
            bf4<1>(x[j], x[j + 4], x[j + 8], x[j + 12]); }
#pragma unroll
        for (int e = 0; e < 16; ++e) pb[e] = x[e]; }
    __syncthreads();
    { const int span = 16;
        for (int b = opaque_tid(); b < 4096; b += NTHREADS) { const int j = b & (span - 1); const int base = ((b - j) << 2) + j;
            const int i0 = PADI(base), i1 = PADI(base + span), i2 = PADI(base + 2 * span), i3 = PADI(base + 3 * span);
            const float2 w1 = make_float2(__builtin_amdgcn_cosf((float)j * (1.0f / 64.0f)), __builtin_amdgcn_sinf((float)j * (1.0f / 64.0f))), w2 = cmul(w1, w1), w3 = cmul(w2, w1);
            float2 a0 = a[i0], a1 = cmul(a[i1], w1), a2 = cmul(a[i2], w2), a3 = cmul(a[i3], w3);
            bf4<1>(a0, a1, a2, a3);
            a[i0] = a0; a[i1] = a1; a[i2] = a2; a[i3] = a3; }
        __syncthreads(); }
    r16_inv_pass<256>(a);
    r16_inv_pass<4096>(a);
}
__device__ __forceinline__ void hy_load8(const bf16_t* __restrict__ row, int t0, u32x4& v, float& xl, float& xh) {
    v = *(const u32x4*)(row + t0); xl = t0 > 0 ? bf2f(row[t0 - 1]) : 0.f; xh = (t0 + 8 < L_TOK) ? bf2f(row[t0 + 8]) : 0.f;
}
__device__ __forceinline__ void hy_calc8(const u32x4 v, float xl, float xh, const float (&w)[4], float (&o)[8]) {
    float x[10];
    x[0] = xl; x[9] = xh;
    x[1] = lo_bf(v.x); x[2] = hi_bf(v.x); x[3] = lo_bf(v.y); x[4] = hi_bf(v.y); x[5] = lo_bf(v.z); x[6] = hi_bf(v.z); x[7] = lo_bf(v.w); x[8] = hi_bf(v.w);
#pragma unroll
    for (int e = 0; e < 8; ++e) o[e] = w[0] * x[e] + w[1] * x[e + 1] + w[2] * x[e + 2] + w[3];
}
__device__ __forceinline__ void hy_val8(const bf16_t* __restrict__ row, int t0, const float (&w)[4], float (&o)[8]) { u32x4 v; float xl, xh; hy_load8(row, t0, v, xl, xh); hy_calc8(v, xl, xh, w, o); }
struct HyCh { const bf16_t* __restrict__ ru; const bf16_t* __restrict__ r1; const bf16_t* __restrict__ r2; float wu[4], w1[4], w2[4]; };

constexpr int SD_W4B = 0  , SD_GFX = 512, SD_GBX = 528, SD_EF = 544, SD_EB = 560, SD_VH = 576, SD_VT = 592, SD_END = 608;
constexpr int NCHUNK = L_TOK / 8;

template <int ORDER>
__device__ void hy_conv(const HyCh& hc, float2* cf, float* side, unsigned char* scratch) {
    const int tid = opaque_tid(); float* cff = (float*)cf;
    f32x4* __restrict__ heo = (f32x4*)(scratch + HS_HEO); const float* __restrict__ z2g = (const float*)(scratch + HS_Z2);
    if (tid < 15) side[SD_EF + tid] = CFF(16369 + tid); else if (tid >= 32 && tid < 47) side[SD_EB + tid - 32] = CFF(32768 - (16369 + tid - 32));
    __syncthreads();
    fft_fwd(cf);
    for (int k = tid; k <= 8192; k += NTHREADS) { const int kp = (16384 - k) & 16383; const float2 a = cf[PADI(rev4_14(k))], bq = cf[PADI(rev4_14(kp))];
        const float bx = bq.x, by = -bq.y; const float sc = 1.0f / 16384.0f;
        heo[k] = (f32x4){0.5f * (a.x + bx) * sc, 0.5f * (a.y + by) * sc, 0.5f * (a.y - by) * sc, -0.5f * (a.x - bx) * sc}; }
    __syncthreads();
    {
        u32x4 rv[4]; float rl[4], rh[4]; f32x4 z0[4], z1[4];
#pragma unroll
        for (int i = 0; i < 4; ++i) { const int c = tid + NTHREADS * i;
            if (ORDER == 0) hy_load8(hc.ru, 8 * c, rv[i], rl[i], rh[i]); else { z0[i] = *(const f32x4*)(z2g + 8 * c); z1[i] = *(const f32x4*)(z2g + 8 * c + 4); } }
#pragma unroll
        for (int i = 0; i < 4; ++i) { const int c = tid + NTHREADS * i; float v[8];
            if (ORDER == 0) hy_calc8(rv[i], rl[i], rh[i], hc.wu, v);
            else { v[0] = z0[i][0]; v[1] = z0[i][1]; v[2] = z0[i][2]; v[3] = z0[i][3]; v[4] = z1[i][0]; v[5] = z1[i][1]; v[6] = z1[i][2]; v[7] = z1[i][3]; }
            float2* d = cf + PADI(4 * c); d[0] = make_float2(v[0], v[1]); d[1] = make_float2(v[2], v[3]); d[2] = make_float2(v[4], v[5]); d[3] = make_float2(v[6], v[7]);
            if (i == 0 && tid < 2) {
#pragma unroll
                for (int e = 0; e < 8; ++e) side[SD_VH + 8 * tid + e] = v[e]; } }
        if (tid < 2) { const int c = NCHUNK - 2 + tid; float v[8];
            if (ORDER == 0) hy_val8(hc.ru, 8 * c, hc.wu, v);
            else { const f32x4 p0 = *(const f32x4*)(z2g + 8 * c), p1 = *(const f32x4*)(z2g + 8 * c + 4); v[0] = p0[0]; v[1] = p0[1]; v[2] = p0[2]; v[3] = p0[3]; v[4] = p1[0]; v[5] = p1[1]; v[6] = p1[2]; v[7] = p1[3]; }
            float2* d = cf + PADI(4 * c); d[0] = make_float2(v[0], v[1]); d[1] = make_float2(v[2], v[3]); d[2] = make_float2(v[4], v[5]); d[3] = make_float2(v[6], v[7]);
#pragma unroll
            for (int e = 0; e < 8; ++e) side[SD_VT + 8 * tid + e] = v[e]; } }
    for (int i = L_TOK / 2 + tid; i < 16384; i += NTHREADS) cf[PADI(i)] = make_float2(0.f, 0.f);
    __syncthreads();
    fft_fwd(cf);
#pragma unroll 4
    for (int k = tid; k <= 8192; k += NTHREADS) { const int kp = (16384 - k) & 16383; const unsigned ik = PADI(rev4_14(k)), ikp = PADI(rev4_14(kp)); const float2 a = cf[ik], bq = cf[ikp];
        const float bx = bq.x, by = -bq.y;
        const float2 XE = make_float2(0.5f * (a.x + bx), 0.5f * (a.y + by)), XO = make_float2(0.5f * (a.y - by), -0.5f * (a.x - bx));
        const f32x4 hh = heo[k]; const float2 HE = make_float2(hh[0], hh[1]), HO = make_float2(hh[2], hh[3]);
        float sn, cs; hw_sincos((float)k / 16384.0f, sn, cs); const float2 w = make_float2(cs, -sn);
        const float2 xoho = cmul(XO, HO), wx = cmul(w, xoho), xehe = cmul(XE, HE), xeho = cmul(XE, HO), xohe = cmul(XO, HE);
        const float2 YE = make_float2(xehe.x + wx.x, xehe.y + wx.y), YO = make_float2(xeho.x + xohe.x, xeho.y + xohe.y);
        cf[ik] = make_float2(YE.x - YO.y, YE.y + YO.x); cf[ikp] = make_float2(YE.x + YO.y, -YE.y + YO.x); }
    __syncthreads();
    fft_inv(cf);
    if (tid < 16) { const int t = tid; float d = 0.f;
        for (int s = t + 16384; s < L_TOK; ++s) { const int l = s - t; const float wrong = l == 16384 ? 0.f : side[SD_EF + 16399 - l]; d += (side[SD_GBX + l - 16384] - wrong) * side[SD_VT + s - 16384]; }
        CFF(t) += d; }
    else if (tid >= 32 && tid < 48) { const int t = 16384 + tid - 32; float d = 0.f;
        for (int s = 0; s <= t - 16384; ++s) { const int l = t - s; const float wrong = l == 16384 ? 0.f : side[SD_EB + 16399 - l]; d += (side[SD_GFX + l - 16384] - wrong) * side[SD_VH + s]; }
        CFF(t) += d; }
    __syncthreads();
}

__device__ void hyena_unit(const Params& p, int layer, int ch, unsigned char* smem, unsigned char* scratch) {
    const int tid = opaque_tid(); float2* cf = (float2*)smem; float* cff = (float*)smem; float* side = (float*)(smem + 139264);
    const bf16_t* hyin = (const bf16_t*)(p.ws + OFF_HYIN);
    HyCh hc; hc.ru = hyin + (size_t)ch * LP; hc.r1 = hyin + (size_t)(1024 + ch) * LP; hc.r2 = hyin + (size_t)(2048 + ch) * LP;
    { const float* cw = p.conv_w + (size_t)layer * 3 * 3072; const float* cb = p.conv_b + (size_t)layer * 3072;
#pragma unroll
      for (int jj = 0; jj < 3; ++jj) { hc.wu[jj] = cw[jj * 3072 + ch]; hc.w1[jj] = cw[jj * 3072 + 1024 + ch]; hc.w2[jj] = cw[jj * 3072 + 2048 + ch]; }
      hc.wu[3] = cb[ch]; hc.w1[3] = cb[1024 + ch]; hc.w2[3] = cb[2048 + ch]; }
    const float sk0 = p.skip[(layer * 2 + 0) * 1024 + ch], sk1 = p.skip[(layer * 2 + 1) * 1024 + ch];
    float* __restrict__ z2g = (float*)(scratch + HS_Z2); float* __restrict__ g2f = (float*)(scratch + HS_G2F); float* __restrict__ g2b = (float*)(scratch + HS_G2B);
    bf16_t* __restrict__ hyout = (bf16_t*)(p.ws + OFF_HYOUT) + (size_t)ch * LP;
    __syncthreads();
    { bf16_t* w4b = (bf16_t*)(side + SD_W4B);
      for (int i = tid; i < 16 * 64; i += NTHREADS) { const int n = i >> 6, k = i & 63; w4b[i] = n < 4 ? f2bf(p.f_w4[((size_t)layer * 64 + k) * 4096 + n * 1024 + ch]) : (bf16_t)0; }
      __syncthreads();
      const bf16_t* __restrict__ h3b = (const bf16_t*)(p.ws + OFF_H3) + (size_t)layer * L_TOK * 64;
      const int lane = tid & 63, wv = tid >> 6, col = lane & 15, quad = lane >> 4;
      const float dk = col < 4 ? fabsf(p.decay[((layer * 2 + (col >> 1)) * 2 + (col & 1)) * 1024 + ch]) * (1.4426950408889634f / (float)(L_TOK - 1)) : 0.f;
      const bf16x8 b0 = *(const bf16x8*)(w4b + col * 64 + quad * 8), b1 = *(const bf16x8*)(w4b + col * 64 + 32 + quad * 8);
      for (int gb = wv; gb < L_TOK / 16; gb += 64) {
          bf16x8 a0[8], a1[8];
#pragma unroll
          for (int i = 0; i < 8; ++i) { const int g = min(gb + 8 * i, L_TOK / 16 - 1); const bf16_t* hr = h3b + (size_t)(g * 16 + col) * 64 + quad * 8; a0[i] = *(const bf16x8*)hr; a1[i] = *(const bf16x8*)(hr + 32); }
#pragma unroll
          for (int i = 0; i < 8; ++i) { const int g = gb + 8 * i;
              if (g < L_TOK / 16) {
                  f32x4 acc = (f32x4){0.f, 0.f, 0.f, 0.f};
                  acc = __builtin_amdgcn_mfma_f32_16x16x32_bf16(a0[i], b0, acc, 0, 0, 0); acc = __builtin_amdgcn_mfma_f32_16x16x32_bf16(a1[i], b1, acc, 0, 0, 0);
                  if (col < 4) { const int lag0 = g * 16 + quad * 4; float v[4];
#pragma unroll
                      for (int r = 0; r < 4; ++r) v[r] = acc[r] * __builtin_amdgcn_exp2f(-(float)(lag0 + r) * dk);
                      if (col == 2) *(f32x4*)(g2f + lag0) = (f32x4){v[0], v[1], v[2], v[3]};
                      else if (col == 3) *(f32x4*)(g2b + lag0) = (f32x4){v[0], v[1], v[2], v[3]};
                      else if (col == 0) { if (lag0 < NMAIN) { float2* d = cf + PADI(lag0 >> 1); d[0] = make_float2(v[0], v[1]); d[1] = make_float2(v[2], v[3]); }
                                           else { side[SD_GFX + lag0 - NMAIN] = v[0]; side[SD_GFX + lag0 - NMAIN + 1] = v[1]; side[SD_GFX + lag0 - NMAIN + 2] = v[2]; side[SD_GFX + lag0 - NMAIN + 3] = v[3]; } }
                      else { if (lag0 < NMAIN) {
#pragma unroll
                                 for (int r = 0; r < 4; ++r) if (lag0 + r >= 1) CFF(32768 - lag0 - r) = v[r]; }
                             else { side[SD_GBX + lag0 - NMAIN] = v[0]; side[SD_GBX + lag0 - NMAIN + 1] = v[1]; side[SD_GBX + lag0 - NMAIN + 2] = v[2]; side[SD_GBX + lag0 - NMAIN + 3] = v[3]; } } } } } }
      if (tid == 0) CFF(NMAIN) = 0.f;
      __syncthreads(); }
    hy_conv<0>(hc, cf, side, scratch);
    {   u32x4 ru_[4], r1_[4]; float ul[4], uh[4], xl[4], xh[4];
#pragma unroll
        for (int i = 0; i < 4; ++i) { const int c = tid + NTHREADS * i; hy_load8(hc.ru, 8 * c, ru_[i], ul[i], uh[i]); hy_load8(hc.r1, 8 * c, r1_[i], xl[i], xh[i]); }
#pragma unroll
        for (int i = 0; i < 5; ++i) { const int c = i < 4 ? tid + NTHREADS * i : NCHUNK - 2 + tid;
            if (i < 4 || tid < 2) { float u8[8], x8[8];
                if (i < 4) { hy_calc8(ru_[i], ul[i], uh[i], hc.wu, u8); hy_calc8(r1_[i], xl[i], xh[i], hc.w1, x8); } else { hy_val8(hc.ru, 8 * c, hc.wu, u8); hy_val8(hc.r1, 8 * c, hc.w1, x8); }
                const float2* s = cf + PADI(4 * c); const float2 y0 = s[0], y1 = s[1], y2 = s[2], y3 = s[3];
                const f32x4 o0 = (f32x4){x8[0] * (y0.x + sk0 * u8[0]), x8[1] * (y0.y + sk0 * u8[1]), x8[2] * (y1.x + sk0 * u8[2]), x8[3] * (y1.y + sk0 * u8[3])};
                const f32x4 o1 = (f32x4){x8[4] * (y2.x + sk0 * u8[4]), x8[5] * (y2.y + sk0 * u8[5]), x8[6] * (y3.x + sk0 * u8[6]), x8[7] * (y3.y + sk0 * u8[7])};
                *(f32x4*)(z2g + 8 * c) = o0; *(f32x4*)(z2g + 8 * c + 4) = o1; } } }
    __syncthreads();
    {   f32x4 gfq[8], gbq[8];
#pragma unroll
        for (int i = 0; i < 8; ++i) { const int lag0 = 4 * (tid + NTHREADS * i); gfq[i] = *(const f32x4*)(g2f + lag0); gbq[i] = *(const f32x4*)(g2b + lag0); }
#pragma unroll
        for (int i = 0; i < 8; ++i) { const int lag0 = 4 * (tid + NTHREADS * i); float2* d = cf + PADI(lag0 >> 1); d[0] = make_float2(gfq[i][0], gfq[i][1]); d[1] = make_float2(gfq[i][2], gfq[i][3]);
#pragma unroll
            for (int r = 0; r < 4; ++r) if (lag0 + r >= 1) CFF(32768 - lag0 - r) = gbq[i][r]; }
        if (tid < 4) { const int lag0 = NMAIN + 4 * tid; const f32x4 gf = *(const f32x4*)(g2f + lag0), gb = *(const f32x4*)(g2b + lag0);
#pragma unroll
            for (int r = 0; r < 4; ++r) { side[SD_GFX + lag0 - NMAIN + r] = gf[r]; side[SD_GBX + lag0 - NMAIN + r] = gb[r]; } } }
    if (tid == 0) CFF(NMAIN) = 0.f;
    __syncthreads();
    hy_conv<1>(hc, cf, side, scratch);
    {   u32x4 r2_[4]; float xl[4], xh[4]; f32x4 z0[4], z1[4];
#pragma unroll
        for (int i = 0; i < 4; ++i) { const int c = tid + NTHREADS * i; hy_load8(hc.r2, 8 * c, r2_[i], xl[i], xh[i]); z0[i] = *(const f32x4*)(z2g + 8 * c); z1[i] = *(const f32x4*)(z2g + 8 * c + 4); }
#pragma unroll
        for (int i = 0; i < 5; ++i) { const int c = i < 4 ? tid + NTHREADS * i : NCHUNK - 2 + tid;
            if (i < 4 || tid < 2) { float x8[8]; f32x4 p0, p1;
                if (i < 4) { hy_calc8(r2_[i], xl[i], xh[i], hc.w2, x8); p0 = z0[i]; p1 = z1[i]; } else { hy_val8(hc.r2, 8 * c, hc.w2, x8); p0 = *(const f32x4*)(z2g + 8 * c); p1 = *(const f32x4*)(z2g + 8 * c + 4); }
                const float2* s = cf + PADI(4 * c); const float2 y0 = s[0], y1 = s[1], y2 = s[2], y3 = s[3];
                u32x4 w; w.x = cvt_pk_bf16(x8[0] * (y0.x + sk1 * p0[0]), x8[1] * (y0.y + sk1 * p0[1])); w.y = cvt_pk_bf16(x8[2] * (y1.x + sk1 * p0[2]), x8[3] * (y1.y + sk1 * p0[3]));
                w.z = cvt_pk_bf16(x8[4] * (y2.x + sk1 * p1[0]), x8[5] * (y2.y + sk1 * p1[1])); w.w = cvt_pk_bf16(x8[6] * (y3.x + sk1 * p1[2]), x8[7] * (y3.y + sk1 * p1[3]));
                *(u32x4*)(hyout + 8 * c) = w; } } }
    __syncthreads();
}

__device__ void transpose_unit(const Params& p, int ct, int tt, unsigned char* smem) {
    const int tid = opaque_tid(); bf16_t* tile = (bf16_t*)smem;
    const bf16_t* hyout = (const bf16_t*)(p.ws + OFF_HYOUT); bf16_t* ya = (bf16_t*)(p.ws + OFF_GATE);
    __syncthreads();
    { const int cl = tid >> 3, t8 = (tid & 7) * 8; *(u32x4*)(tile + cl * 72 + t8) = *(const u32x4*)(hyout + (size_t)(ct * 64 + cl) * LP + tt * 64 + t8); }
    __syncthreads();
    { const int tl = tid >> 3, c8 = (tid & 7) * 8; const int t = tt * 64 + tl;
      if (t < L_TOK) { bf16_t* gp = ya + (size_t)t * 1024 + ct * 64 + c8; const u32x4 g = *(const u32x4*)gp;
          float v[8];
#pragma unroll
          for (int i = 0; i < 8; ++i) v[i] = bf2f(tile[(c8 + i) * 72 + tl]);
          u32x4 w; w.x = cvt_pk_bf16(v[0] * lo_bf(g.x), v[1] * hi_bf(g.x)); w.y = cvt_pk_bf16(v[2] * lo_bf(g.y), v[3] * hi_bf(g.y)); w.z = cvt_pk_bf16(v[4] * lo_bf(g.z), v[5] * hi_bf(g.z)); w.w = cvt_pk_bf16(v[6] * lo_bf(g.w), v[7] * hi_bf(g.w));
          *(u32x4*)gp = w; } }
}

__device__ void phase_final(const Params& p) {
    const int tid = opaque_tid(), lane = tid & 63, wv = tid >> 6; const float* h = (const float*)(p.ws + OFF_H);
    for (int l = NMETA + blockIdx.x * 8 + wv; l < L_TOK; l += gridDim.x * 8) { const f32x4* row = (const f32x4*)(h + (size_t)l * DM); f32x4 v[8]; float ss = 0.f;
#pragma unroll
        for (int i = 0; i < 8; ++i) { v[i] = row[i * 64 + lane]; ss += v[i][0] * v[i][0] + v[i][1] * v[i][1] + v[i][2] * v[i][2] + v[i][3] * v[i][3]; }
        ss = wave_sum(ss); const float inv = rsqrtf(ss * (1.0f / DM) + 1e-6f); f32x4* o = (f32x4*)(p.out + (size_t)(l - NMETA) * DM);
#pragma unroll
        for (int i = 0; i < 8; ++i) { const f32x4 gg = ((const f32x4*)p.final_g)[i * 64 + lane]; o[i * 64 + lane] = v[i] * inv * gg; } }
}

__device__ void mini_branch(const Params& p) {
    const int tid = opaque_tid(), lane = tid & 63, wv = tid >> 6, nt_ = blockIdx.x * 8 + wv;
    if (nt_ < 128) { const int rc = lane & 15, quad = lane >> 4; const int n0 = nt_ * 16;
        const bf16_t* mg = (const bf16_t*)(p.ws + OFF_MERGE); bf16_t* mb = (bf16_t*)(p.ws + OFF_M);
        float tot[4] = {0.f, 0.f, 0.f, 0.f};
#pragma unroll 1
        for (int br = 0; br < 3; ++br) { const bf16_t* A = (const bf16_t*)(p.ws + OFF_GATE + (size_t)br * SZ_GATE) + (size_t)(NMAIN + rc) * 1024 + quad * 8;
            const bf16_t* B = (const bf16_t*)(p.ws + OFF_WA + (size_t)br * SZ_WBR) + (size_t)(n0 + rc) * 1024 + quad * 8;
            f32x4 acc = (f32x4){0.f, 0.f, 0.f, 0.f};
#pragma unroll 1
            for (int kb = 0; kb < 32; kb += 8) { bf16x8 av[8], bv[8];
#pragma unroll
                for (int i = 0; i < 8; ++i) { av[i] = *(const bf16x8*)(A + (kb + i) * 32); bv[i] = *(const bf16x8*)(B + (kb + i) * 32); }
#pragma unroll
                for (int i = 0; i < 8; ++i) acc = __builtin_amdgcn_mfma_f32_16x16x32_bf16(av[i], bv[i], acc, 0, 0, 0); }
#pragma unroll
            for (int r = 0; r < 4; ++r) tot[r] += acc[r] * bf2f(mg[(size_t)(NMAIN + quad * 4 + r) * 6144 + br * 2048 + n0 + rc]); }
#pragma unroll
        for (int r = 0; r < 4; ++r) mb[(size_t)(NMAIN + quad * 4 + r) * DM + n0 + rc] = f2bf(tot[r]); }
}
__device__ void mini_out(const Params& p, int layer) {
    const int tid = opaque_tid(), lane = tid & 63, wv = tid >> 6, nt_ = blockIdx.x * 8 + wv;
    if (nt_ < 128) { const int rc = lane & 15, quad = lane >> 4; const int n0 = nt_ * 16;
        const bf16_t* A = (const bf16_t*)(p.ws + OFF_M) + (size_t)(NMAIN + rc) * DM + quad * 8; const bf16_t* B = (const bf16_t*)(p.ws + OFF_WO) + (size_t)(n0 + rc) * DM + quad * 8;
        f32x4 acc = (f32x4){0.f, 0.f, 0.f, 0.f};
#pragma unroll 1
        for (int kb = 0; kb < 64; kb += 8) { bf16x8 av[8], bv[8];
#pragma unroll
            for (int i = 0; i < 8; ++i) { av[i] = *(const bf16x8*)(A + (kb + i) * 32); bv[i] = *(const bf16x8*)(B + (kb + i) * 32); }
#pragma unroll
            for (int i = 0; i < 8; ++i) acc = __builtin_amdgcn_mfma_f32_16x16x32_bf16(av[i], bv[i], acc, 0, 0, 0); }
        float* h = (float*)(p.ws + OFF_H);
#pragma unroll
        for (int r = 0; r < 4; ++r) { const size_t row = NMAIN + quad * 4 + r; const float bs = layer == 0 ? p.x[(row - NMETA) * DM + n0 + rc] : h[row * DM + n0 + rc]; h[row * DM + n0 + rc] = bs + acc[r]; } }
}

enum { OP_P1 = 0, OP_SYNC, OP_GEMM, OP_NA, OP_HYENA, OP_TRANS, OP_NOP };
__global__ void __launch_bounds__(512, 2) hybrid_fwd(Params p) {
    extern __shared__ __attribute__((aligned(16))) unsigned char smem[];
    cg::grid_group grid = cg::this_grid();
    LAS unsigned char* lds = (LAS unsigned char*)smem;
    const int bid = blockIdx.x, G = gridDim.x;
    phase_prep0(p, smem);
    constexpr int NOPS = 17;
#pragma clang loop unroll(disable)
    for (int step = 0; step < 2 * NOPS; ++step) {
        const int layer = step / NOPS, s = step - layer * NOPS;
        int op, kind = 0;
        switch (s) {
        case 0: op = OP_P1; break;
        case 2: op = OP_GEMM; kind = K_IN; break;
        case 3: case 4: op = OP_NOP; break;
        case 6: op = OP_GEMM; kind = K_FNA; break;
        case 7: op = OP_NA; break;
        case 8: op = OP_HYENA; break;
        case 10: op = OP_GEMM; kind = K_FNB; break;
        case 11: op = OP_TRANS; break;
        case 13: op = OP_GEMM; kind = K_BR; break;
        case 15: op = OP_GEMM; kind = K_OUT; break;
        default: op = OP_SYNC; break;
        }
        if (op == OP_NOP) { }
        else if (op == OP_SYNC) { grid.sync(); }
        else if (op == OP_GEMM) {
            Gemm g; g.base = (const char*)p.ws; g.jumpA = 0; g.jumpB = 0;
            switch (kind) {
            case K_FNA: g.lda = 384; g.ldb = FN1P; g.nt = 6; g.ksplit = 3; g.jumpB = (long)((size_t)1024 * PROWS * 2) - 384l; break;
            case K_FNB: g.lda = 256; g.ldb = 256; g.nt = 4; g.ksplit = 4; break;
            case K_BR:  g.lda = 1024; g.ldb = 1024; g.nt = 16; g.ksplit = 16; break;
            default:    g.lda = DM; g.ldb = DM; g.nt = 32; g.ksplit = 32; break;
            }
            SchedAny S{kind, G, bid}; EpiAny E{kind, p.ws, layer, p.x, p.meta};
            pg8::gemm_phase(lds, g, S, E);
            if (kind == K_BR) mini_branch(p); else if (kind == K_OUT) mini_out(p, layer);
        }
        else if (op == OP_P1) { phase_p1(p, layer, smem); }
        else if (op == OP_NA) { na_phase(p, layer, smem); if (bid == G - 1) na_meta_unit(p, layer); }
        else if (op == OP_HYENA) { for (int ch = bid; ch < 1024; ch += G) hyena_unit(p, layer, ch, smem, (unsigned char*)p.out + (size_t)bid * HS_STRIDE); }
        else { for (int u = bid; u < 16 * 257; u += G) transpose_unit(p, u & 15, u >> 4, smem); }
    }
    phase_final(p);
}

extern "C" void kernel_launch(void* const* d_in, const int* in_sizes, int n_in, void* d_out, int out_size, void* d_ws, size_t ws_size, hipStream_t stream) {
    static int grid_blocks = 0;
    if (grid_blocks == 0) {
        if (n_in != 23 || ws_size < WS_END) { fprintf(stderr, "kernel_launch: need 23 inputs and %zu bytes of workspace (got %d, %zu)\n", (size_t)WS_END, n_in, ws_size); grid_blocks = -1; return; }
        int dev = 0, cus = 0, per_cu = 0;
        hipGetDevice(&dev); hipDeviceGetAttribute(&cus, hipDeviceAttributeMultiprocessorCount, dev);
        if (hipFuncSetAttribute((const void*)hybrid_fwd, hipFuncAttributeMaxDynamicSharedMemorySize, LDS_BYTES) != hipSuccess) { fprintf(stderr, "kernel_launch: hipFuncSetAttribute failed\n"); grid_blocks = -1; return; }
        hipOccupancyMaxActiveBlocksPerMultiprocessor(&per_cu, (const void*)hybrid_fwd, NTHREADS, LDS_BYTES);
        if (per_cu < 1) per_cu = 1;
        grid_blocks = cus * per_cu;
        if (grid_blocks > 256) grid_blocks = 256;
    }
    if (grid_blocks < 0) return;
    Params p{};
    const float** f = (const float**)&p;
    for (int i = 0; i < 23; ++i) f[i] = (const float*)d_in[i];
    p.out = (float*)d_out; p.ws = (unsigned char*)d_ws;
    void* args[] = {&p};
    hipError_t e = hipLaunchCooperativeKernel((const void*)hybrid_fwd, dim3(grid_blocks), dim3(NTHREADS), args, LDS_BYTES, stream);
    if (e != hipSuccess) fprintf(stderr, "cooperative launch failed: %s (grid %d)\n", hipGetErrorString(e), grid_blocks);
}
```

Before: 6.158 ms.

## Batch Hyena filter generation per block, prefetch weight conversion and transpose tiles

Hyena implicit-filter generation now runs once per block for all four of its channels. A single MFMA pass uses 16 useful output columns instead of 4 of 16, and writes the filters in bf16 to scratch, from which each channel reloads them into LDS. The weight fp32→bf16 conversion and the hyena-output transpose become grid-stride loops with a register prefetch of the next tile and double-buffered LDS, so global load latency overlaps with compute. The FFT post-processing loop is re-indexed to walk bit-reversed storage contiguously. The kernel now requires exactly 256 co-resident blocks and extra workspace, and the filters lose precision by being stored in bf16.

```diff
diff --git a/kernel.hip b/kernel.hip
--- a/kernel.hip
+++ b/kernel.hip
@@ -41,8 +41,10 @@
 constexpr size_t OFF_FB = OFF_FA + (size_t)512 * 384 * 2;
 constexpr size_t OFF_H3 = OFF_FB + (size_t)FN1 * 256 * 256 * 2;
 constexpr size_t WS_END = OFF_H3 + (size_t)2 * L_TOK * 64 * 4;
-constexpr size_t HS_HEO = 0, HS_CORR = 131328, HS_Z2 = HS_CORR + 65536, HS_G2F = HS_Z2 + 65792, HS_G2B = HS_G2F + 65792, HS_STRIDE = HS_G2B + 65792;
-static_assert(HS_STRIDE * 256 <= (size_t)NMAIN * DM * 4, "scratch overflow");
+constexpr size_t HS_HEO = 0, HS_Z2 = 131328, HS_G2 = HS_Z2 + 65792, HSW_STRIDE = HS_G2 + 65792;
+constexpr size_t FILT_BYTES = (size_t)L_TOK * 2, HSD_STRIDE = 393728;
+constexpr size_t WS_END2 = WS_END + 256 * HSW_STRIDE;
+static_assert(HSD_STRIDE >= 12 * FILT_BYTES && HSD_STRIDE * 256 <= (size_t)NMAIN * DM * 4, "scratch overflow");
 
 struct Params {
     const float* x; const float* meta; const float* norm_g; const float* w_in; const float* conv_w; const float* conv_b;
@@ -373,29 +375,33 @@
       __syncthreads(); }
 }
 
-__device__ __forceinline__ void convert_tile(const float* src, int K, int N, bf16_t* dst, int kt, int nt_, float* tile  ) {
-    const int tid = opaque_tid();
-    __syncthreads();
-#pragma unroll
-    for (int ps = 0; ps < 2; ++ps) { const int kl = ps * 32 + (tid >> 4), n4 = (tid & 15) * 4;
-        const f32x4 v = *(const f32x4*)(src + (size_t)(kt * 64 + kl) * N + nt_ * 64 + n4);
-        tile[kl * 65 + n4] = v[0]; tile[kl * 65 + n4 + 1] = v[1]; tile[kl * 65 + n4 + 2] = v[2]; tile[kl * 65 + n4 + 3] = v[3]; }
-    __syncthreads();
-    const int nl = tid >> 3, k8 = (tid & 7) * 8;
-    u32x4 w; w.x = cvt_pk_bf16(tile[(k8 + 0) * 65 + nl], tile[(k8 + 1) * 65 + nl]); w.y = cvt_pk_bf16(tile[(k8 + 2) * 65 + nl], tile[(k8 + 3) * 65 + nl]);
-    w.z = cvt_pk_bf16(tile[(k8 + 4) * 65 + nl], tile[(k8 + 5) * 65 + nl]); w.w = cvt_pk_bf16(tile[(k8 + 6) * 65 + nl], tile[(k8 + 7) * 65 + nl]);
-    *(u32x4*)(dst + (size_t)(nt_ * 64 + nl) * K + kt * 64 + k8) = w;
+__device__ void convert_matrix(const float* __restrict__ src, int K, int N, bf16_t* __restrict__ dst, int kshift  , int total, float* tile  ) {
+    const int tid = opaque_tid(), G = gridDim.x; const int kl0 = tid >> 4, n4 = (tid & 15) * 4, nl = tid >> 3, k8 = (tid & 7) * 8;
+    f32x4 pv0 = (f32x4){0.f, 0.f, 0.f, 0.f}, pv1 = pv0;
+    int t = blockIdx.x;
+    if (t < total) { const int kt = t & ((1 << kshift) - 1), nt_ = t >> kshift; const float* s = src + (size_t)(kt * 64 + kl0) * N + nt_ * 64 + n4; pv0 = *(const f32x4*)s; pv1 = *(const f32x4*)(s + (size_t)32 * N); }
+    int buf = 0;
+    for (; t < total; t += G) { float* tl = tile + buf * (64 * 65); const int kt = t & ((1 << kshift) - 1), nt_ = t >> kshift;
+        tl[kl0 * 65 + n4] = pv0[0]; tl[kl0 * 65 + n4 + 1] = pv0[1]; tl[kl0 * 65 + n4 + 2] = pv0[2]; tl[kl0 * 65 + n4 + 3] = pv0[3];
+        tl[(32 + kl0) * 65 + n4] = pv1[0]; tl[(32 + kl0) * 65 + n4 + 1] = pv1[1]; tl[(32 + kl0) * 65 + n4 + 2] = pv1[2]; tl[(32 + kl0) * 65 + n4 + 3] = pv1[3];
+        { const int tn = t + G; if (tn < total) { const int kt2 = tn & ((1 << kshift) - 1), nt2 = tn >> kshift; const float* s = src + (size_t)(kt2 * 64 + kl0) * N + nt2 * 64 + n4; pv0 = *(const f32x4*)s; pv1 = *(const f32x4*)(s + (size_t)32 * N); } }
+        __syncthreads();
+        u32x4 w; w.x = cvt_pk_bf16(tl[(k8 + 0) * 65 + nl], tl[(k8 + 1) * 65 + nl]); w.y = cvt_pk_bf16(tl[(k8 + 2) * 65 + nl], tl[(k8 + 3) * 65 + nl]);
+        w.z = cvt_pk_bf16(tl[(k8 + 4) * 65 + nl], tl[(k8 + 5) * 65 + nl]); w.w = cvt_pk_bf16(tl[(k8 + 6) * 65 + nl], tl[(k8 + 7) * 65 + nl]);
+        *(u32x4*)(dst + (size_t)(nt_ * 64 + nl) * K + kt * 64 + k8) = w;
+        buf ^= 1; }
+    __syncthreads();
 }
 
 __device__ void phase_p1(const Params& p, int layer, unsigned char* smem) {
     const int tid = opaque_tid(), bid = blockIdx.x, G = gridDim.x;
     float* tile = (float*)smem;
     { const float* win = p.w_in + (size_t)layer * DM * NIN;
-      for (int t = bid; t < 32 * 256; t += G) convert_tile(win, DM, NIN, (bf16_t*)(p.ws + OFF_WT), t & 31, t >> 5, tile);
+      convert_matrix(win, DM, NIN, (bf16_t*)(p.ws + OFF_WT), 5, 32 * 256, tile);
       for (int br = 0; br < 3; ++br) { const float* wsrc = (br == 0 ? p.w_a : br == 1 ? p.w_b : p.w_c) + (size_t)layer * 1024 * DM;
-          for (int t = bid; t < 16 * 32; t += G) convert_tile(wsrc, 1024, DM, (bf16_t*)(p.ws + OFF_WA + br * SZ_WBR), t & 15, t >> 4, tile); }
+          convert_matrix(wsrc, 1024, DM, (bf16_t*)(p.ws + OFF_WA + br * SZ_WBR), 4, 16 * 32, tile); }
       const float* wo = p.w_out + (size_t)layer * DM * DM;
-      for (int t = bid; t < 32 * 32; t += G) convert_tile(wo, DM, DM, (bf16_t*)(p.ws + OFF_WO), t & 31, t >> 5, tile);
+      convert_matrix(wo, DM, DM, (bf16_t*)(p.ws + OFF_WO), 5, 32 * 32, tile);
       __syncthreads(); }
     { float* tileT = (float*)smem;
       float* ctab = tileT + 256 * 32;
@@ -701,9 +707,9 @@
     if (tid < 15) side[SD_EF + tid] = CFF(16369 + tid); else if (tid >= 32 && tid < 47) side[SD_EB + tid - 32] = CFF(32768 - (16369 + tid - 32));
     __syncthreads();
     fft_fwd(cf);
-    for (int k = tid; k <= 8192; k += NTHREADS) { const int kp = (16384 - k) & 16383; const float2 a = cf[PADI(rev4_14(k))], bq = cf[PADI(rev4_14(kp))];
+    for (int j = tid; j <= 8192; j += NTHREADS) { const unsigned i_ = j < 8192 ? ((((unsigned)j >> 1) << 2) | ((unsigned)j & 1u)) : 2u; const unsigned k = rev4_14(i_); const unsigned kp = (16384u - k) & 16383u; const float2 a = cf[PADI(i_)], bq = cf[PADI(rev4_14(kp))];
         const float bx = bq.x, by = -bq.y; const float sc = 1.0f / 16384.0f;
-        heo[k] = (f32x4){0.5f * (a.x + bx) * sc, 0.5f * (a.y + by) * sc, 0.5f * (a.y - by) * sc, -0.5f * (a.x - bx) * sc}; }
+        heo[j] = (f32x4){0.5f * (a.x + bx) * sc, 0.5f * (a.y + by) * sc, 0.5f * (a.y - by) * sc, -0.5f * (a.x - bx) * sc}; }
     __syncthreads();
     {
         u32x4 rv[4]; float rl[4], rh[4]; f32x4 z0[4], z1[4];
@@ -728,10 +734,10 @@
     __syncthreads();
     fft_fwd(cf);
 #pragma unroll 4
-    for (int k = tid; k <= 8192; k += NTHREADS) { const int kp = (16384 - k) & 16383; const unsigned ik = PADI(rev4_14(k)), ikp = PADI(rev4_14(kp)); const float2 a = cf[ik], bq = cf[ikp];
+    for (int j = tid; j <= 8192; j += NTHREADS) { const unsigned i_ = j < 8192 ? ((((unsigned)j >> 1) << 2) | ((unsigned)j & 1u)) : 2u; const unsigned k = rev4_14(i_); const unsigned kp = (16384u - k) & 16383u; const unsigned ik = PADI(i_), ikp = PADI(rev4_14(kp)); const float2 a = cf[ik], bq = cf[ikp];
         const float bx = bq.x, by = -bq.y;
         const float2 XE = make_float2(0.5f * (a.x + bx), 0.5f * (a.y + by)), XO = make_float2(0.5f * (a.y - by), -0.5f * (a.x - bx));
-        const f32x4 hh = heo[k]; const float2 HE = make_float2(hh[0], hh[1]), HO = make_float2(hh[2], hh[3]);
+        const f32x4 hh = heo[j]; const float2 HE = make_float2(hh[0], hh[1]), HO = make_float2(hh[2], hh[3]);
         float sn, cs; hw_sincos((float)k / 16384.0f, sn, cs); const float2 w = make_float2(cs, -sn);
         const float2 xoho = cmul(XO, HO), wx = cmul(w, xoho), xehe = cmul(XE, HE), xeho = cmul(XE, HO), xohe = cmul(XO, HE);
         const float2 YE = make_float2(xehe.x + wx.x, xehe.y + wx.y), YO = make_float2(xeho.x + xohe.x, xeho.y + xohe.y);
@@ -747,8 +753,67 @@
     __syncthreads();
 }
 
-__device__ void hyena_unit(const Params& p, int layer, int ch, unsigned char* smem, unsigned char* scratch) {
+__device__ void filt_to_lds(const bf16_t* __restrict__ gfp, const bf16_t* __restrict__ gbp, float2* cf, float* side) {
+    const int tid = opaque_tid(); float* cff = (float*)cf;
+    u32x4 qf[4], qb[4];
+#pragma unroll
+    for (int i = 0; i < 4; ++i) { const int c = tid + NTHREADS * i; qf[i] = *(const u32x4*)(gfp + 8 * c); qb[i] = *(const u32x4*)(gbp + 8 * c); }
+#pragma unroll
+    for (int i = 0; i < 4; ++i) { const int c = tid + NTHREADS * i, lag0 = 8 * c; const u32x4 f = qf[i], g = qb[i];
+        float2* d = cf + PADI(4 * c); d[0] = make_float2(lo_bf(f.x), hi_bf(f.x)); d[1] = make_float2(lo_bf(f.y), hi_bf(f.y)); d[2] = make_float2(lo_bf(f.z), hi_bf(f.z)); d[3] = make_float2(lo_bf(f.w), hi_bf(f.w));
+        if (lag0 >= 1) CFF(32768 - lag0) = lo_bf(g.x);
+        CFF(32768 - lag0 - 1) = hi_bf(g.x); CFF(32768 - lag0 - 2) = lo_bf(g.y); CFF(32768 - lag0 - 3) = hi_bf(g.y); CFF(32768 - lag0 - 4) = lo_bf(g.z); CFF(32768 - lag0 - 5) = hi_bf(g.z); CFF(32768 - lag0 - 6) = lo_bf(g.w); CFF(32768 - lag0 - 7) = hi_bf(g.w); }
+    if (tid < 2) { const int c = NCHUNK - 2 + tid; const u32x4 f = *(const u32x4*)(gfp + 8 * c), g = *(const u32x4*)(gbp + 8 * c); float* sf = side + SD_GFX + 8 * tid; float* sb = side + SD_GBX + 8 * tid;
+        sf[0] = lo_bf(f.x); sf[1] = hi_bf(f.x); sf[2] = lo_bf(f.y); sf[3] = hi_bf(f.y); sf[4] = lo_bf(f.z); sf[5] = hi_bf(f.z); sf[6] = lo_bf(f.w); sf[7] = hi_bf(f.w);
+        sb[0] = lo_bf(g.x); sb[1] = hi_bf(g.x); sb[2] = lo_bf(g.y); sb[3] = hi_bf(g.y); sb[4] = lo_bf(g.z); sb[5] = hi_bf(g.z); sb[6] = lo_bf(g.w); sb[7] = hi_bf(g.w); }
+    if (tid == 0) CFF(NMAIN) = 0.f;
+    __syncthreads();
+}
+
+__device__ void hyena_filters(const Params& p, int layer, unsigned char* smem, unsigned char* scrD, unsigned char* scrW) {
     const int tid = opaque_tid(); float2* cf = (float2*)smem; float* cff = (float*)smem; float* side = (float*)(smem + 139264);
+    const int bid = blockIdx.x;
+    __syncthreads();
+    bf16_t* w4b = (bf16_t*)(side + SD_W4B);
+    for (int i = tid; i < 16 * 64; i += NTHREADS) { const int row = i >> 6, k = i & 63; w4b[i] = f2bf(p.f_w4[((size_t)layer * 64 + k) * 4096 + (row & 3) * 1024 + bid + 256 * (row >> 2)]); }
+    __syncthreads();
+    const bf16_t* __restrict__ h3b = (const bf16_t*)(p.ws + OFF_H3) + (size_t)layer * L_TOK * 64;
+    const int lane = tid & 63, wv = tid >> 6, col = lane & 15, quad = lane >> 4;
+    const int chq = bid + 256 * quad;
+    float dk[4];
+#pragma unroll
+    for (int f = 0; f < 4; ++f) dk[f] = fabsf(p.decay[((layer * 2 + (f >> 1)) * 2 + (f & 1)) * 1024 + chq]) * (1.4426950408889634f / (float)(L_TOK - 1));
+    const bf16x8 b0 = *(const bf16x8*)(w4b + col * 64 + quad * 8), b1 = *(const bf16x8*)(w4b + col * 64 + 32 + quad * 8);
+    bf16_t* __restrict__ g2 = (bf16_t*)(scrW + HS_G2);
+    bf16_t* __restrict__ fq = (bf16_t*)(scrD) + (size_t)(quad > 0 ? quad - 1 : 0) * 4 * L_TOK;
+#define FG_LOAD(A0, A1, GB) do { _Pragma("unroll") for (int i = 0; i < 8; ++i) { const bf16_t* hr = h3b + (size_t)(((GB) + 8 * i) * 16 + col) * 64 + quad * 8; A0[i] = *(const bf16x8*)hr; A1[i] = *(const bf16x8*)(hr + 32); } } while (0)
+#define FG_GROUP(X0, X1, G_) do { f32x4 acc = (f32x4){0.f, 0.f, 0.f, 0.f}; \
+        acc = __builtin_amdgcn_mfma_f32_16x16x32_bf16(b0, X0, acc, 0, 0, 0); acc = __builtin_amdgcn_mfma_f32_16x16x32_bf16(b1, X1, acc, 0, 0, 0); \
+        const int lag = (G_) * 16 + col; const float fl = -(float)lag; \
+        const float v0 = acc[0] * __builtin_amdgcn_exp2f(fl * dk[0]), v1 = acc[1] * __builtin_amdgcn_exp2f(fl * dk[1]), v2 = acc[2] * __builtin_amdgcn_exp2f(fl * dk[2]), v3 = acc[3] * __builtin_amdgcn_exp2f(fl * dk[3]); \
+        if (quad == 0) { g2[lag] = f2bf(v2); g2[L_TOK + lag] = f2bf(v3); \
+            if (lag < NMAIN) { CFF(lag) = v0; if (lag >= 1) CFF(32768 - lag) = v1; } else { side[SD_GFX + lag - NMAIN] = v0; side[SD_GBX + lag - NMAIN] = v1; } } \
+        else { fq[lag] = f2bf(v0); fq[L_TOK + lag] = f2bf(v1); fq[2 * L_TOK + lag] = f2bf(v2); fq[3 * L_TOK + lag] = f2bf(v3); } } while (0)
+#define FG_PROC(A0, A1, GB) do { _Pragma("unroll") for (int i = 0; i < 8; ++i) FG_GROUP(A0[i], A1[i], (GB) + 8 * i); } while (0)
+    { bf16x8 pa0[8], pa1[8], pb0[8], pb1[8];
+      FG_LOAD(pa0, pa1, wv);
+#pragma unroll 1
+      for (int m = 0; m < 16; m += 2) { const int gbA = wv + 64 * m, gbB = gbA + 64;
+          FG_LOAD(pb0, pb1, gbB);
+          FG_PROC(pa0, pa1, gbA);
+          if (m + 2 < 16) FG_LOAD(pa0, pa1, gbB + 64);
+          FG_PROC(pb0, pb1, gbB); }
+      if (wv == 0) { const bf16_t* hr = h3b + (size_t)(1024 * 16 + col) * 64 + quad * 8; const bf16x8 x0 = *(const bf16x8*)hr, x1 = *(const bf16x8*)(hr + 32); FG_GROUP(x0, x1, 1024); } }
+#undef FG_LOAD
+#undef FG_GROUP
+#undef FG_PROC
+    if (tid == 0) CFF(NMAIN) = 0.f;
+    __syncthreads();
+}
+
+__device__ void hyena_unit(const Params& p, int layer, int q, unsigned char* smem, unsigned char* scrD, unsigned char* scratch) {
+    const int tid = opaque_tid(); float2* cf = (float2*)smem; float* cff = (float*)smem; float* side = (float*)(smem + 139264);
+    const int ch = blockIdx.x + 256 * q;
     const bf16_t* hyin = (const bf16_t*)(p.ws + OFF_HYIN);
     HyCh hc; hc.ru = hyin + (size_t)ch * LP; hc.r1 = hyin + (size_t)(1024 + ch) * LP; hc.r2 = hyin + (size_t)(2048 + ch) * LP;
     { const float* cw = p.conv_w + (size_t)layer * 3 * 3072; const float* cb = p.conv_b + (size_t)layer * 3072;
@@ -756,38 +821,10 @@
       for (int jj = 0; jj < 3; ++jj) { hc.wu[jj] = cw[jj * 3072 + ch]; hc.w1[jj] = cw[jj * 3072 + 1024 + ch]; hc.w2[jj] = cw[jj * 3072 + 2048 + ch]; }
       hc.wu[3] = cb[ch]; hc.w1[3] = cb[1024 + ch]; hc.w2[3] = cb[2048 + ch]; }
     const float sk0 = p.skip[(layer * 2 + 0) * 1024 + ch], sk1 = p.skip[(layer * 2 + 1) * 1024 + ch];
-    float* __restrict__ z2g = (float*)(scratch + HS_Z2); float* __restrict__ g2f = (float*)(scratch + HS_G2F); float* __restrict__ g2b = (float*)(scratch + HS_G2B);
+    float* __restrict__ z2g = (float*)(scratch + HS_Z2);
+    const bf16_t* filt = q == 0 ? (const bf16_t*)(scratch + HS_G2) - 2 * (size_t)L_TOK : (const bf16_t*)scrD + (size_t)(q - 1) * 4 * L_TOK;
     bf16_t* __restrict__ hyout = (bf16_t*)(p.ws + OFF_HYOUT) + (size_t)ch * LP;
-    __syncthreads();
-    { bf16_t* w4b = (bf16_t*)(side + SD_W4B);
-      for (int i = tid; i < 16 * 64; i += NTHREADS) { const int n = i >> 6, k = i & 63; w4b[i] = n < 4 ? f2bf(p.f_w4[((size_t)layer * 64 + k) * 4096 + n * 1024 + ch]) : (bf16_t)0; }
-      __syncthreads();
-      const bf16_t* __restrict__ h3b = (const bf16_t*)(p.ws + OFF_H3) + (size_t)layer * L_TOK * 64;
-      const int lane = tid & 63, wv = tid >> 6, col = lane & 15, quad = lane >> 4;
-      const float dk = col < 4 ? fabsf(p.decay[((layer * 2 + (col >> 1)) * 2 + (col & 1)) * 1024 + ch]) * (1.4426950408889634f / (float)(L_TOK - 1)) : 0.f;
-      const bf16x8 b0 = *(const bf16x8*)(w4b + col * 64 + quad * 8), b1 = *(const bf16x8*)(w4b + col * 64 + 32 + quad * 8);
-      for (int gb = wv; gb < L_TOK / 16; gb += 64) {
-          bf16x8 a0[8], a1[8];
-#pragma unroll
-          for (int i = 0; i < 8; ++i) { const int g = min(gb + 8 * i, L_TOK / 16 - 1); const bf16_t* hr = h3b + (size_t)(g * 16 + col) * 64 + quad * 8; a0[i] = *(const bf16x8*)hr; a1[i] = *(const bf16x8*)(hr + 32); }
-#pragma unroll
-          for (int i = 0; i < 8; ++i) { const int g = gb + 8 * i;
-              if (g < L_TOK / 16) {
-                  f32x4 acc = (f32x4){0.f, 0.f, 0.f, 0.f};
-                  acc = __builtin_amdgcn_mfma_f32_16x16x32_bf16(a0[i], b0, acc, 0, 0, 0); acc = __builtin_amdgcn_mfma_f32_16x16x32_bf16(a1[i], b1, acc, 0, 0, 0);
-                  if (col < 4) { const int lag0 = g * 16 + quad * 4; float v[4];
-#pragma unroll
-                      for (int r = 0; r < 4; ++r) v[r] = acc[r] * __builtin_amdgcn_exp2f(-(float)(lag0 + r) * dk);
-                      if (col == 2) *(f32x4*)(g2f + lag0) = (f32x4){v[0], v[1], v[2], v[3]};
-                      else if (col == 3) *(f32x4*)(g2b + lag0) = (f32x4){v[0], v[1], v[2], v[3]};
-                      else if (col == 0) { if (lag0 < NMAIN) { float2* d = cf + PADI(lag0 >> 1); d[0] = make_float2(v[0], v[1]); d[1] = make_float2(v[2], v[3]); }
-                                           else { side[SD_GFX + lag0 - NMAIN] = v[0]; side[SD_GFX + lag0 - NMAIN + 1] = v[1]; side[SD_GFX + lag0 - NMAIN + 2] = v[2]; side[SD_GFX + lag0 - NMAIN + 3] = v[3]; } }
-                      else { if (lag0 < NMAIN) {
-#pragma unroll
-                                 for (int r = 0; r < 4; ++r) if (lag0 + r >= 1) CFF(32768 - lag0 - r) = v[r]; }
-                             else { side[SD_GBX + lag0 - NMAIN] = v[0]; side[SD_GBX + lag0 - NMAIN + 1] = v[1]; side[SD_GBX + lag0 - NMAIN + 2] = v[2]; side[SD_GBX + lag0 - NMAIN + 3] = v[3]; } } } } } }
-      if (tid == 0) CFF(NMAIN) = 0.f;
-      __syncthreads(); }
+    if (q > 0) { __syncthreads(); filt_to_lds(filt, filt + L_TOK, cf, side); }
     hy_conv<0>(hc, cf, side, scratch);
     {   u32x4 ru_[4], r1_[4]; float ul[4], uh[4], xl[4], xh[4];
 #pragma unroll
@@ -801,18 +838,7 @@
                 const f32x4 o1 = (f32x4){x8[4] * (y2.x + sk0 * u8[4]), x8[5] * (y2.y + sk0 * u8[5]), x8[6] * (y3.x + sk0 * u8[6]), x8[7] * (y3.y + sk0 * u8[7])};
                 *(f32x4*)(z2g + 8 * c) = o0; *(f32x4*)(z2g + 8 * c + 4) = o1; } } }
     __syncthreads();
-    {   f32x4 gfq[8], gbq[8];
-#pragma unroll
-        for (int i = 0; i < 8; ++i) { const int lag0 = 4 * (tid + NTHREADS * i); gfq[i] = *(const f32x4*)(g2f + lag0); gbq[i] = *(const f32x4*)(g2b + lag0); }
-#pragma unroll
-        for (int i = 0; i < 8; ++i) { const int lag0 = 4 * (tid + NTHREADS * i); float2* d = cf + PADI(lag0 >> 1); d[0] = make_float2(gfq[i][0], gfq[i][1]); d[1] = make_float2(gfq[i][2], gfq[i][3]);
-#pragma unroll
-            for (int r = 0; r < 4; ++r) if (lag0 + r >= 1) CFF(32768 - lag0 - r) = gbq[i][r]; }
-        if (tid < 4) { const int lag0 = NMAIN + 4 * tid; const f32x4 gf = *(const f32x4*)(g2f + lag0), gb = *(const f32x4*)(g2b + lag0);
-#pragma unroll
-            for (int r = 0; r < 4; ++r) { side[SD_GFX + lag0 - NMAIN + r] = gf[r]; side[SD_GBX + lag0 - NMAIN + r] = gb[r]; } } }
-    if (tid == 0) CFF(NMAIN) = 0.f;
-    __syncthreads();
+    filt_to_lds(filt + 2 * (size_t)L_TOK, filt + 3 * (size_t)L_TOK, cf, side);
     hy_conv<1>(hc, cf, side, scratch);
     {   u32x4 r2_[4]; float xl[4], xh[4]; f32x4 z0[4], z1[4];
 #pragma unroll
@@ -828,19 +854,28 @@
     __syncthreads();
 }
 
-__device__ void transpose_unit(const Params& p, int ct, int tt, unsigned char* smem) {
-    const int tid = opaque_tid(); bf16_t* tile = (bf16_t*)smem;
-    const bf16_t* hyout = (const bf16_t*)(p.ws + OFF_HYOUT); bf16_t* ya = (bf16_t*)(p.ws + OFF_GATE);
-    __syncthreads();
-    { const int cl = tid >> 3, t8 = (tid & 7) * 8; *(u32x4*)(tile + cl * 72 + t8) = *(const u32x4*)(hyout + (size_t)(ct * 64 + cl) * LP + tt * 64 + t8); }
-    __syncthreads();
-    { const int tl = tid >> 3, c8 = (tid & 7) * 8; const int t = tt * 64 + tl;
-      if (t < L_TOK) { bf16_t* gp = ya + (size_t)t * 1024 + ct * 64 + c8; const u32x4 g = *(const u32x4*)gp;
-          float v[8];
-#pragma unroll
-          for (int i = 0; i < 8; ++i) v[i] = bf2f(tile[(c8 + i) * 72 + tl]);
-          u32x4 w; w.x = cvt_pk_bf16(v[0] * lo_bf(g.x), v[1] * hi_bf(g.x)); w.y = cvt_pk_bf16(v[2] * lo_bf(g.y), v[3] * hi_bf(g.y)); w.z = cvt_pk_bf16(v[4] * lo_bf(g.z), v[5] * hi_bf(g.z)); w.w = cvt_pk_bf16(v[6] * lo_bf(g.w), v[7] * hi_bf(g.w));
-          *(u32x4*)gp = w; } }
+__device__ void transpose_phase(const Params& p, unsigned char* smem) {
+    const int tid = opaque_tid(), G = gridDim.x; bf16_t* tile0 = (bf16_t*)smem;
+    const bf16_t* __restrict__ hyout = (const bf16_t*)(p.ws + OFF_HYOUT); bf16_t* ya = (bf16_t*)(p.ws + OFF_GATE);
+    const int cl = tid >> 3, t8 = (tid & 7) * 8, tl = tid >> 3, c8 = (tid & 7) * 8;
+    u32x4 ph = (u32x4){0u, 0u, 0u, 0u}, pg = ph;
+    constexpr int TOT = 16 * 257;
+    int u = blockIdx.x;
+    __syncthreads();
+    if (u < TOT) { const int ct = u & 15, tt = u >> 4; ph = *(const u32x4*)(hyout + (size_t)(ct * 64 + cl) * LP + tt * 64 + t8); const int t = tt * 64 + tl; if (t < L_TOK) pg = *(const u32x4*)(ya + (size_t)t * 1024 + ct * 64 + c8); }
+    int buf = 0;
+    for (; u < TOT; u += G) { bf16_t* tile = tile0 + buf * (64 * 72); const int ct = u & 15, tt = u >> 4;
+        *(u32x4*)(tile + cl * 72 + t8) = ph; const u32x4 g = pg;
+        { const int un = u + G; if (un < TOT) { const int ct2 = un & 15, tt2 = un >> 4; ph = *(const u32x4*)(hyout + (size_t)(ct2 * 64 + cl) * LP + tt2 * 64 + t8); const int t2 = tt2 * 64 + tl; if (t2 < L_TOK) pg = *(const u32x4*)(ya + (size_t)t2 * 1024 + ct2 * 64 + c8); } }
+        __syncthreads();
+        const int t = tt * 64 + tl;
+        if (t < L_TOK) { float v[8];
+#pragma unroll
+            for (int i = 0; i < 8; ++i) v[i] = bf2f(tile[(c8 + i) * 72 + tl]);
+            u32x4 w; w.x = cvt_pk_bf16(v[0] * lo_bf(g.x), v[1] * hi_bf(g.x)); w.y = cvt_pk_bf16(v[2] * lo_bf(g.y), v[3] * hi_bf(g.y)); w.z = cvt_pk_bf16(v[4] * lo_bf(g.z), v[5] * hi_bf(g.z)); w.w = cvt_pk_bf16(v[6] * lo_bf(g.w), v[7] * hi_bf(g.w));
+            *(u32x4*)(ya + (size_t)t * 1024 + ct * 64 + c8) = w; }
+        buf ^= 1; }
+    __syncthreads();
 }
 
 __device__ void phase_final(const Params& p) {
@@ -930,8 +965,11 @@
         }
         else if (op == OP_P1) { phase_p1(p, layer, smem); }
         else if (op == OP_NA) { na_phase(p, layer, smem); if (bid == G - 1) na_meta_unit(p, layer); }
-        else if (op == OP_HYENA) { for (int ch = bid; ch < 1024; ch += G) hyena_unit(p, layer, ch, smem, (unsigned char*)p.out + (size_t)bid * HS_STRIDE); }
-        else { for (int u = bid; u < 16 * 257; u += G) transpose_unit(p, u & 15, u >> 4, smem); }
+        else if (op == OP_HYENA) { unsigned char* scrD = (unsigned char*)p.out + (size_t)bid * HSD_STRIDE; unsigned char* scrW = p.ws + WS_END + (size_t)bid * HSW_STRIDE;
+            hyena_filters(p, layer, smem, scrD, scrW);
+#pragma clang loop unroll(disable)
+            for (int q = 0; q < 4; ++q) hyena_unit(p, layer, q, smem, scrD, scrW); }
+        else { transpose_phase(p, smem); }
     }
     phase_final(p);
 }
@@ -939,7 +977,7 @@
 extern "C" void kernel_launch(void* const* d_in, const int* in_sizes, int n_in, void* d_out, int out_size, void* d_ws, size_t ws_size, hipStream_t stream) {
     static int grid_blocks = 0;
     if (grid_blocks == 0) {
-        if (n_in != 23 || ws_size < WS_END) { fprintf(stderr, "kernel_launch: need 23 inputs and %zu bytes of workspace (got %d, %zu)\n", (size_t)WS_END, n_in, ws_size); grid_blocks = -1; return; }
+        if (n_in != 23 || ws_size < WS_END2) { fprintf(stderr, "kernel_launch: need 23 inputs and %zu bytes of workspace (got %d, %zu)\n", (size_t)WS_END2, n_in, ws_size); grid_blocks = -1; return; }
         int dev = 0, cus = 0, per_cu = 0;
         hipGetDevice(&dev); hipDeviceGetAttribute(&cus, hipDeviceAttributeMultiprocessorCount, dev);
         if (hipFuncSetAttribute((const void*)hybrid_fwd, hipFuncAttributeMaxDynamicSharedMemorySize, LDS_BYTES) != hipSuccess) { fprintf(stderr, "kernel_launch: hipFuncSetAttribute failed\n"); grid_blocks = -1; return; }
@@ -947,6 +985,7 @@
         if (per_cu < 1) per_cu = 1;
         grid_blocks = cus * per_cu;
         if (grid_blocks > 256) grid_blocks = 256;
+        if (grid_blocks != 256) { fprintf(stderr, "kernel_launch: this kernel needs 256 co-resident workgroups (got %d)\n", grid_blocks); grid_blocks = -1; return; }
     }
     if (grid_blocks < 0) return;
     Params p{};
```

Result: faster. 5.712 ms (-7.2%).
